# Performance work log

Measured on AMD Instinct MI355X. Metric: run time of the kernel, lower is better.

Reference implementation:

```python
"""Hybrid decoder layer stack (Hymba-style parallel head groups).

Each layer: macaron half-step SwiGLU FFN -> parallel token mixing (MLA head group
+ forgetting-attention head group sharing one combined input projection and one
output projection) -> macaron half-step SwiGLU FFN; pre-RMSNorm before every
sub-layer, per-head QK RMS normalisation inside both attention groups.
16 learned meta tokens are prepended (placed in their own leading partial block
of 128, left-padded with masked slots) and dropped from the output.

Inputs:  x (BATCH, SEQ, D_MODEL) float32, meta_tokens (N_META, D_MODEL),
         per-layer parameters stacked on a leading DEPTH axis.
Output:  (BATCH, SEQ, D_MODEL).
"""
import math
import jax, jax.numpy as jnp
from jax import lax
import numpy as np

D_MODEL = 1024
BATCH = 2
SEQ = 8192
DEPTH = 1

N_META = 16
BLOCK = 128
D_FF = 2816
EPS = 1e-6
NEG_INF = -1e30
MLA_HEADS = 8
MLA_Q_RANK = 256
MLA_KV_RANK = 128
MLA_NOPE_DIM = 64
MLA_ROPE_DIM = 32
MLA_QK_DIM = MLA_NOPE_DIM + MLA_ROPE_DIM
MLA_V_DIM = 64
ROPE_THETA = 10000.0
FOX_HEADS = 8
FOX_HEAD_DIM = 64
D_MIX = MLA_HEADS * MLA_V_DIM + FOX_HEADS * FOX_HEAD_DIM
IN_SPLITS = (MLA_Q_RANK, MLA_KV_RANK, MLA_ROPE_DIM, 3 * FOX_HEADS * FOX_HEAD_DIM, FOX_HEADS)
D_IN = sum(IN_SPLITS)


def rms_norm(x, g):
    xf = x.astype(jnp.float32)
    y = xf * lax.rsqrt(jnp.mean(xf * xf, axis=-1, keepdims=True) + EPS)
    return (y * g.astype(jnp.float32)).astype(x.dtype)


def swiglu(x, w_gate, w_up, w_down):
    return (jax.nn.silu(x @ w_gate) * (x @ w_up)) @ w_down


def rope(x, pos):
    half = x.shape[-1] // 2
    inv_freq = 1.0 / (ROPE_THETA ** (jnp.arange(half, dtype=jnp.float32) / half))
    ang = pos.astype(jnp.float32)[:, None] * inv_freq[None, :]
    cos = jnp.cos(ang)[None, :, None, :].astype(x.dtype)
    sin = jnp.sin(ang)[None, :, None, :].astype(x.dtype)
    x1, x2 = x[..., :half], x[..., half:]
    return jnp.concatenate([x1 * cos - x2 * sin, x2 * cos + x1 * sin], axis=-1)


def block_causal_attention(q, k, v, scale, key_valid, cum=None):
    """Causal softmax attention swept in BLOCK-query blocks.
    q, k: (B, L, H, dk); v: (B, L, H, dv); key_valid: (L,) bool;
    cum: optional (B, L, H) float32 cumulative log-forget, adds cum[t] - cum[s].
    Query block i reads the key prefix [0, (i+1)*BLOCK)."""
    L = q.shape[1]
    outs = []
    for i in range(L // BLOCK):
        q0, q1 = i * BLOCK, (i + 1) * BLOCK
        s = jnp.einsum('bqhd,bkhd->bhqk', q[:, q0:q1], k[:, :q1],
                       preferred_element_type=jnp.float32) * scale
        if cum is not None:
            cq = jnp.transpose(cum[:, q0:q1], (0, 2, 1))[:, :, :, None]
            ck = jnp.transpose(cum[:, :q1], (0, 2, 1))[:, :, None, :]
            s = s + (cq - ck)
        q_pos = q0 + jnp.arange(BLOCK)
        k_pos = jnp.arange(q1)
        mask = (k_pos[None, :] <= q_pos[:, None]) & key_valid[None, :q1]
        s = jnp.where(mask[None, None], s, NEG_INF)
        p = jax.nn.softmax(s, axis=-1).astype(v.dtype)
        outs.append(jnp.einsum('bhqk,bkhd->bqhd', p, v[:, :q1]))
    return jnp.concatenate(outs, axis=1)


def hybrid_mixer(u, pos, key_valid, w_in, g_cq, w_uq, g_ckv, w_ukv, g_q_mla, g_k_mla,
                 b_forget, g_q_fox, g_k_fox, w_out):
    B, L, _ = u.shape
    proj = u @ w_in
    offs = [int(o) for o in np.cumsum(IN_SPLITS)[:-1]]
    c_q, c_kv, k_pe, fox_qkv, f_logit = jnp.split(proj, offs, axis=-1)

    q = (rms_norm(c_q, g_cq) @ w_uq).reshape(B, L, MLA_HEADS, MLA_QK_DIM)
    q = rms_norm(q, g_q_mla)
    q = jnp.concatenate([q[..., :MLA_NOPE_DIM], rope(q[..., MLA_NOPE_DIM:], pos)], axis=-1)
    kv = (rms_norm(c_kv, g_ckv) @ w_ukv).reshape(B, L, MLA_HEADS, MLA_NOPE_DIM + MLA_V_DIM)
    k_nope, v = kv[..., :MLA_NOPE_DIM], kv[..., MLA_NOPE_DIM:]
    k_pe_b = jnp.broadcast_to(k_pe[:, :, None, :], (B, L, MLA_HEADS, MLA_ROPE_DIM))
    k = rms_norm(jnp.concatenate([k_nope, k_pe_b], axis=-1), g_k_mla)
    k = jnp.concatenate([k[..., :MLA_NOPE_DIM], rope(k[..., MLA_NOPE_DIM:], pos)], axis=-1)
    o_mla = block_causal_attention(q, k, v, 1.0 / math.sqrt(MLA_QK_DIM), key_valid)

    fq, fk, fv = jnp.split(fox_qkv.reshape(B, L, 3, FOX_HEADS, FOX_HEAD_DIM), 3, axis=2)
    fq = rms_norm(fq[:, :, 0], g_q_fox)
    fk = rms_norm(fk[:, :, 0], g_k_fox)
    fv = fv[:, :, 0]
    log_f = jax.nn.log_sigmoid(f_logit.astype(jnp.float32) + b_forget.astype(jnp.float32))
    cum = jnp.cumsum(log_f, axis=1)
    o_fox = block_causal_attention(fq, fk, fv, 1.0 / math.sqrt(FOX_HEAD_DIM), key_valid, cum)

    o = jnp.concatenate([o_mla.reshape(B, L, MLA_HEADS * MLA_V_DIM),
                         o_fox.reshape(B, L, FOX_HEADS * FOX_HEAD_DIM)], axis=-1)
    return o @ w_out


def setup_inputs(seed: int = 0) -> dict:
    key = jax.random.key(seed)
    ks = jax.random.split(key, 24)
    f32 = jnp.float32

    def nrm(k, shape, fan_in):
        return jax.random.normal(k, shape, f32) * (fan_in ** -0.5)

    def gain(k, n):
        return 1.0 + 0.02 * jax.random.normal(k, (DEPTH, n), f32)

    return {
        "x": jax.random.normal(ks[0], (BATCH, SEQ, D_MODEL), f32),
        "meta_tokens": jax.random.normal(ks[1], (N_META, D_MODEL), f32),
        "g_ffn1": gain(ks[2], D_MODEL),
        "w1_gate": nrm(ks[3], (DEPTH, D_MODEL, D_FF), D_MODEL),
        "w1_up": nrm(ks[4], (DEPTH, D_MODEL, D_FF), D_MODEL),
        "w1_down": nrm(ks[5], (DEPTH, D_FF, D_MODEL), D_FF),
        "g_mix": gain(ks[6], D_MODEL),
        "w_in": nrm(ks[7], (DEPTH, D_MODEL, D_IN), D_MODEL),
        "g_cq": gain(ks[8], MLA_Q_RANK),
        "w_uq": nrm(ks[9], (DEPTH, MLA_Q_RANK, MLA_HEADS * MLA_QK_DIM), MLA_Q_RANK),
        "g_ckv": gain(ks[10], MLA_KV_RANK),
        "w_ukv": nrm(ks[11], (DEPTH, MLA_KV_RANK, MLA_HEADS * (MLA_NOPE_DIM + MLA_V_DIM)), MLA_KV_RANK),
        "g_q_mla": gain(ks[12], MLA_QK_DIM),
        "g_k_mla": gain(ks[13], MLA_QK_DIM),
        "b_forget": jax.random.uniform(ks[14], (DEPTH, FOX_HEADS), f32, 1.0, 4.0),
        "g_q_fox": gain(ks[15], FOX_HEAD_DIM),
        "g_k_fox": gain(ks[16], FOX_HEAD_DIM),
        "w_out": nrm(ks[17], (DEPTH, D_MIX, D_MODEL), D_MIX),
        "g_ffn2": gain(ks[18], D_MODEL),
        "w2_gate": nrm(ks[19], (DEPTH, D_MODEL, D_FF), D_MODEL),
        "w2_up": nrm(ks[20], (DEPTH, D_MODEL, D_FF), D_MODEL),
        "w2_down": nrm(ks[21], (DEPTH, D_FF, D_MODEL), D_FF),
    }


def reference(x, meta_tokens, g_ffn1, w1_gate, w1_up, w1_down, g_mix, w_in, g_cq, w_uq,
              g_ckv, w_ukv, g_q_mla, g_k_mla, b_forget, g_q_fox, g_k_fox, w_out,
              g_ffn2, w2_gate, w2_up, w2_down):
    B = x.shape[0]
    pad = BLOCK - N_META
    meta = jnp.broadcast_to(meta_tokens.astype(x.dtype)[None], (B, N_META, D_MODEL))
    h = jnp.concatenate([jnp.zeros((B, pad, D_MODEL), x.dtype), meta, x], axis=1)
    L = h.shape[1]
    idx = jnp.arange(L)
    key_valid = idx >= pad
    pos = jnp.maximum(idx - pad, 0).astype(jnp.int32)
    for l in range(DEPTH):
        h = h + 0.5 * swiglu(rms_norm(h, g_ffn1[l]), w1_gate[l], w1_up[l], w1_down[l])
        h = h + hybrid_mixer(rms_norm(h, g_mix[l]), pos, key_valid, w_in[l], g_cq[l], w_uq[l],
                             g_ckv[l], w_ukv[l], g_q_mla[l], g_k_mla[l], b_forget[l],
                             g_q_fox[l], g_k_fox[l], w_out[l])
        h = h + 0.5 * swiglu(rms_norm(h, g_ffn2[l]), w2_gate[l], w2_up[l], w2_down[l])
    return h[:, BLOCK:]
```

## Files before the change

kernel.hip:

```cpp
#include <hip/hip_runtime.h>
#include <cstdint>
#include <cstdio>
#include <type_traits>

typedef unsigned short bf16_t;
typedef short bf16x8 __attribute__((ext_vector_type(8)));
typedef float f32x4 __attribute__((ext_vector_type(4)));
typedef unsigned u32x4 __attribute__((ext_vector_type(4)));
typedef unsigned u32x2 __attribute__((ext_vector_type(2)));

constexpr int NB = 2, T = 8192, D = 1024, FF = 2816, M = NB * T, NMETA = 16;
constexpr int PR = 64 + T;
constexpr int NPOS = 16 + T;
constexpr int DQM = 96, DFK = 80, DV = 64;
constexpr float EPS = 1e-6f;
constexpr float LOG2E = 1.4426950408889634f;
constexpr float C2F = 0.125f * LOG2E;
constexpr float C2M = 0.10206207261596577f * LOG2E;

constexpr size_t KiB = 1024, MiB = 1u << 20;
constexpr size_t WS_CTL = 0;
constexpr size_t WS_W1GU = 1 * MiB, WS_W1D = 12 * MiB, WS_W2GU = 18 * MiB, WS_W2D = 29 * MiB, WS_WIN = 35 * MiB, WS_WOUT = 39 * MiB;
constexpr size_t WS_WUQ = 41 * MiB, WS_WUKV = 41 * MiB + 512 * KiB, WS_ROPE = 42 * MiB;
constexpr size_t WS_META = 43 * MiB + 512 * KiB;
constexpr size_t WS_XN = 44 * MiB, WS_CQ = 76 * MiB, WS_CKV = 84 * MiB, WS_KPE = 88 * MiB, WS_LOGF = 90 * MiB, WS_CUM = 90 * MiB + 512 * KiB;
constexpr size_t WS_SSQ1 = 91 * MiB + 256 * KiB, WS_SSQ2 = 92 * MiB + 256 * KiB, WS_SSQCQ = 93 * MiB + 256 * KiB, WS_SSQCKV = 93 * MiB + 512 * KiB, WS_SSQKPE = 93 * MiB + 768 * KiB, WS_SSQQ = 94 * MiB;
constexpr size_t WS_HB = 95 * MiB;
constexpr size_t WS_FQ = 95 * MiB, WS_FK = 111 * MiB + 256 * KiB, WS_FV = 131 * MiB + 512 * KiB, WS_QM = 147 * MiB + 768 * KiB, WS_KM = 172 * MiB, WS_VM = 196 * MiB + 256 * KiB, WS_O = 212 * MiB + 512 * KiB;
constexpr size_t WS_END = 256 * MiB;
static_assert(WS_FQ + (size_t)NB * 8 * PR * 64 * 2 <= WS_FK && WS_FK + (size_t)NB * 8 * PR * DFK * 2 <= WS_FV && WS_FV + (size_t)NB * 8 * PR * 64 * 2 <= WS_QM, "ws map 1");
static_assert(WS_QM + (size_t)NB * 8 * PR * DQM * 2 <= WS_KM && WS_KM + (size_t)NB * 8 * PR * DQM * 2 <= WS_VM && WS_VM + (size_t)NB * 8 * PR * 64 * 2 <= WS_O && WS_O + (size_t)M * D * 2 <= WS_END, "ws map 2");
static_assert(WS_ROPE + (size_t)NPOS * 16 * 8 <= WS_META && WS_CUM + (size_t)NB * 8 * PR * 4 <= WS_SSQ1 && WS_HB + (size_t)M * FF * 2 <= WS_END, "ws map 3");
constexpr size_t MO_XNM = 0, MO_HB = 32 * KiB, MO_H = 128 * KiB, MO_XN = 192 * KiB, MO_SSQ1 = 224 * KiB, MO_CQ = 228 * KiB, MO_SSQCQ = 236 * KiB, MO_CKV = 237 * KiB, MO_SSQCKV = 241 * KiB,
                 MO_KPE = 242 * KiB, MO_SSQKPE = 244 * KiB, MO_LOGF = 245 * KiB, MO_SSQQ = 246 * KiB, MO_FKS = 256 * KiB, MO_FVS = 272 * KiB;

__device__ __forceinline__ float bf2f(bf16_t v) { return __uint_as_float((unsigned)v << 16); }
__device__ __forceinline__ unsigned f2bf(float f) { unsigned u = __float_as_uint(f); return (u + 0x7fffu + ((u >> 16) & 1u)) >> 16; }
__device__ __forceinline__ unsigned pk2(float lo, float hi) { return f2bf(lo) | (f2bf(hi) << 16); }
__device__ __forceinline__ float rsum16(float v) { v += __shfl_xor(v, 1); v += __shfl_xor(v, 2); v += __shfl_xor(v, 4); v += __shfl_xor(v, 8); return v; }
__device__ __forceinline__ float wave_sum(float v) {
#pragma unroll
    for (int o = 1; o < 64; o <<= 1) v += __shfl_xor(v, o);
    return v;
}
__device__ __forceinline__ float sum16f(const float* p) { const f32x4 a = ((const f32x4*)p)[0], b = ((const f32x4*)p)[1], c = ((const f32x4*)p)[2], d = ((const f32x4*)p)[3];
    return ((a[0] + a[1]) + (a[2] + a[3])) + ((b[0] + b[1]) + (b[2] + b[3])) + ((c[0] + c[1]) + (c[2] + c[3])) + ((d[0] + d[1]) + (d[2] + d[3])); }
__device__ __forceinline__ float sum4f(const float* p) { const f32x4 a = *(const f32x4*)p; return (a[0] + a[1]) + (a[2] + a[3]); }
__device__ __forceinline__ float silu_mul(float g, float u) { return g / (1.0f + __expf(-g)) * u; }
__device__ __forceinline__ float log_sigmoid(float x) { return fminf(x, 0.f) - 0.6931471805599453f * __builtin_amdgcn_logf(1.0f + __builtin_amdgcn_exp2f(-LOG2E * fabsf(x))); }

__host__ __device__ __forceinline__ int gu_row_gate(int c) { return 256 * (c >> 7) + (c & 127); }
__host__ __device__ __forceinline__ int rope_slot(int dd) { return 8 * ((dd & 15) >> 2) + 4 * (dd >> 4) + (dd & 3); }
__host__ __device__ __forceinline__ int win_row(int s) {
    if (s < 256) return s;
    if (s < 384) return 256 + (s - 256);
    if (s < 416) return 256 + 128 + rope_slot(s - 384);
    if (s < 1952) { const int i = s - 416, which = i >> 9, head = (i & 511) >> 6, d = i & 63; return 256 * (2 + which * 2 + (head >> 2)) + 128 * (d >> 5) + 32 * (head & 3) + (d & 31); }
    return 256 + 160 + (s - 1952);
}
__host__ __device__ __forceinline__ int wuq_row(int s) { const int h = s / 96, d = s % 96;
    if (d < 64) return 256 * (h >> 2) + 128 * (d >> 5) + 32 * (h & 3) + (d & 31);
    return 512 + 128 * (h & 1) + 32 * (h >> 1) + rope_slot(d - 64); }
__host__ __device__ __forceinline__ int wukv_row(int s) { const int h = s >> 7, d = s & 127;
    if (d < 64) return 256 * (h >> 2) + 128 * (d >> 5) + 32 * (h & 3) + (d & 31);
    const int e = d - 64; return 256 * (2 + (h >> 2)) + 128 * (e >> 5) + 32 * (h & 3) + (e & 31); }

struct KArgs { const float* in[22]; float* out; unsigned char* ws; };
struct RowSet {
    int nrows, meta;
    const bf16_t* XN1; const float* base1; bf16_t* HB; float* H; bf16_t* XN; float* SSQ1;
    bf16_t* CQ; float* SSQCQ; bf16_t* CKV; float* SSQCKV; float* KPE; float* SSQKPE; float* LOGF; float* SSQQ;
};
struct Ctx {
    const float *x, *meta, *g_ffn1, *w1g, *w1u, *w1d, *g_mix, *w_in, *g_cq, *w_uq, *g_ckv, *w_ukv, *g_q_mla, *g_k_mla, *b_forget, *g_q_fox, *g_k_fox, *w_out, *g_ffn2, *w2g, *w2u, *w2d;
    float* out; unsigned char* ws;
    bf16_t *W1GU, *W1D, *W2GU, *W2D, *WIN, *WOUT, *WUQ, *WUKV; float* ROPE;
    bf16_t *FQ, *FK, *FV, *QM, *KM, *VM, *O; float* CUM; float* SSQ2; bf16_t *MFK, *MFV;
    RowSet main, mt;
};
__device__ __forceinline__ Ctx make_ctx(const KArgs& a) {
    Ctx c;
    c.x = a.in[0]; c.meta = a.in[1]; c.g_ffn1 = a.in[2]; c.w1g = a.in[3]; c.w1u = a.in[4]; c.w1d = a.in[5]; c.g_mix = a.in[6]; c.w_in = a.in[7]; c.g_cq = a.in[8]; c.w_uq = a.in[9]; c.g_ckv = a.in[10];
    c.w_ukv = a.in[11]; c.g_q_mla = a.in[12]; c.g_k_mla = a.in[13]; c.b_forget = a.in[14]; c.g_q_fox = a.in[15]; c.g_k_fox = a.in[16]; c.w_out = a.in[17]; c.g_ffn2 = a.in[18]; c.w2g = a.in[19]; c.w2u = a.in[20]; c.w2d = a.in[21];
    c.out = a.out; c.ws = a.ws; unsigned char* ws = a.ws;
    c.W1GU = (bf16_t*)(ws + WS_W1GU); c.W1D = (bf16_t*)(ws + WS_W1D); c.W2GU = (bf16_t*)(ws + WS_W2GU); c.W2D = (bf16_t*)(ws + WS_W2D); c.WIN = (bf16_t*)(ws + WS_WIN); c.WOUT = (bf16_t*)(ws + WS_WOUT);
    c.WUQ = (bf16_t*)(ws + WS_WUQ); c.WUKV = (bf16_t*)(ws + WS_WUKV); c.ROPE = (float*)(ws + WS_ROPE);
    c.FQ = (bf16_t*)(ws + WS_FQ); c.FK = (bf16_t*)(ws + WS_FK); c.FV = (bf16_t*)(ws + WS_FV); c.QM = (bf16_t*)(ws + WS_QM); c.KM = (bf16_t*)(ws + WS_KM); c.VM = (bf16_t*)(ws + WS_VM); c.O = (bf16_t*)(ws + WS_O);
    c.CUM = (float*)(ws + WS_CUM); c.SSQ2 = (float*)(ws + WS_SSQ2);
    RowSet& m = c.main; m.nrows = M; m.meta = 0; m.XN1 = (bf16_t*)(ws + WS_XN); m.base1 = c.x; m.HB = (bf16_t*)(ws + WS_HB); m.H = a.out; m.XN = (bf16_t*)(ws + WS_XN); m.SSQ1 = (float*)(ws + WS_SSQ1);
    m.CQ = (bf16_t*)(ws + WS_CQ); m.SSQCQ = (float*)(ws + WS_SSQCQ); m.CKV = (bf16_t*)(ws + WS_CKV); m.SSQCKV = (float*)(ws + WS_SSQCKV); m.KPE = (float*)(ws + WS_KPE); m.SSQKPE = (float*)(ws + WS_SSQKPE);
    m.LOGF = (float*)(ws + WS_LOGF); m.SSQQ = (float*)(ws + WS_SSQQ);
    unsigned char* mw = ws + WS_META; RowSet& t = c.mt; t.nrows = NMETA; t.meta = 1; t.XN1 = (bf16_t*)(mw + MO_XNM); t.base1 = c.meta; t.HB = (bf16_t*)(mw + MO_HB); t.H = (float*)(mw + MO_H); t.XN = (bf16_t*)(mw + MO_XN);
    t.SSQ1 = (float*)(mw + MO_SSQ1); t.CQ = (bf16_t*)(mw + MO_CQ); t.SSQCQ = (float*)(mw + MO_SSQCQ); t.CKV = (bf16_t*)(mw + MO_CKV); t.SSQCKV = (float*)(mw + MO_SSQCKV); t.KPE = (float*)(mw + MO_KPE);
    t.SSQKPE = (float*)(mw + MO_SSQKPE); t.LOGF = (float*)(mw + MO_LOGF); t.SSQQ = (float*)(mw + MO_SSQQ);
    c.MFK = (bf16_t*)(mw + MO_FKS); c.MFV = (bf16_t*)(mw + MO_FVS);
    return c;
}
__device__ __forceinline__ size_t arow(int b, int h, int p) { return (size_t)((b * 8 + h) * PR + p); }
__device__ __forceinline__ size_t kaddr(int b, int h, int p, int d, int DK) { return ((size_t)((b * 8 + h) * PR + (p & ~63))) * DK + (size_t)((d >> 3) * 512 + (p & 63) * 8 + (d & 7)); }
__device__ __forceinline__ size_t vaddr(int b, int h, int p, int d) { return ((size_t)((b * 8 + h) * PR + (p & ~63))) * 64 + (size_t)((d >> 5) * 2048 + (p & 63) * 32 + (d & 31)); }

constexpr int TSCR = 32 * 68;
__device__ __forceinline__ void st_wt(bf16_t* p, bf16_t v) { __hip_atomic_store(p, v, __ATOMIC_RELAXED, __HIP_MEMORY_SCOPE_AGENT); }
__device__ __forceinline__ void st_wt(float* p, float v) { __hip_atomic_store(p, v, __ATOMIC_RELAXED, __HIP_MEMORY_SCOPE_AGENT); }
template <class MapF>
__device__ __forceinline__ void p0_transpose_item(const float* W, int K, int N, const float* gain, bf16_t* WT, MapF map, float* scr_, int item, int lane) {
    asm volatile("" : "+v"(lane));
    unsigned* scr = (unsigned*)scr_;
    const int nblk = (N + 63) / 64, kb = item / nblk, nb = item % nblk, k0 = 64 * kb, n0 = 64 * nb;
    const int x = lane & 15, kr = lane >> 4, nq = n0 + 4 * x;
    f32x4 e[8], o[8];
#pragma unroll
    for (int j = 0; j < 8; ++j) { const int k = k0 + 8 * j + 2 * kr;
        if (nq < N) { e[j] = *(const f32x4*)(W + (size_t)k * N + nq); o[j] = *(const f32x4*)(W + (size_t)(k + 1) * N + nq); } else { e[j] = (f32x4){0.f, 0.f, 0.f, 0.f}; o[j] = e[j]; } }
#pragma unroll
    for (int j = 0; j < 8; ++j) { const int k = k0 + 8 * j + 2 * kr; float ge = 1.f, go = 1.f; if (gain) { ge = gain[k]; go = gain[k + 1]; }
        u32x4 p; p.x = pk2(e[j].x * ge, o[j].x * go); p.y = pk2(e[j].y * ge, o[j].y * go); p.z = pk2(e[j].z * ge, o[j].z * go); p.w = pk2(e[j].w * ge, o[j].w * go);
        *(u32x4*)(scr + (4 * j + kr) * 68 + 4 * x) = p; }
    asm volatile("s_waitcnt vmcnt(0) lgkmcnt(0)" ::: "memory");
    const int c = lane >> 3;
#pragma unroll
    for (int j = 0; j < 8; ++j) { const int n = (lane & 7) + 8 * j; if (n0 + n < N) { const unsigned* t = scr + (4 * c) * 68 + n;
        const u32x4 v = {t[0], t[68], t[136], t[204]};
        *(u32x4*)(WT + (size_t)map(n0 + n) * K + k0 + 8 * c) = v; } }
    asm volatile("s_waitcnt vmcnt(0) lgkmcnt(0)" ::: "memory");
}
struct MapId { __device__ int operator()(int n) const { return n; } };
struct MapGate { __device__ int operator()(int n) const { return gu_row_gate(n); } };
struct MapUp { __device__ int operator()(int n) const { return gu_row_gate(n) + 128; } };
struct MapWin { __device__ int operator()(int n) const { return win_row(n); } };
struct MapWuq { __device__ int operator()(int n) const { return wuq_row(n); } };
struct MapWukv { __device__ int operator()(int n) const { return wukv_row(n); } };

__device__ __constant__ double INV_FREQ[16] = {1.0, 0.5623413251903491, 0.31622776601683794, 0.1778279410038923, 0.1, 0.05623413251903491, 0.03162277660168379, 0.01778279410038923,
                                               0.01, 0.005623413251903491, 0.0031622776601683794, 0.0017782794100389228, 0.001, 0.0005623413251903491, 0.00031622776601683794, 0.00017782794100389227};
__device__ __forceinline__ void sincos_d(double x, float& s, float& c) {
    const double k = rint(x * 0.15915494309189535); const double r = fma(-k, 6.283185307179586, x) - k * 2.4492935982947064e-16; const double r2 = r * r;
    double ss = 1.0 / 15511210043330985984000000.0, cc = 1.0 / 620448401733239439360000.0;
    const double sf[12] = {1.0 / 25852016738884976640000.0, 1.0 / 51090942171709440000.0, 1.0 / 121645100408832000.0, 1.0 / 355687428096000.0, 1.0 / 1307674368000.0, 1.0 / 6227020800.0, 1.0 / 39916800.0,
                           1.0 / 362880.0, 1.0 / 5040.0, 1.0 / 120.0, 1.0 / 6.0, 1.0};
    const double cf[12] = {1.0 / 1124000727777607680000.0, 1.0 / 2432902008176640000.0, 1.0 / 6402373705728000.0, 1.0 / 20922789888000.0, 1.0 / 87178291200.0, 1.0 / 479001600.0, 1.0 / 3628800.0,
                           1.0 / 40320.0, 1.0 / 720.0, 1.0 / 24.0, 1.0 / 2.0, 1.0};
#pragma unroll
    for (int i = 0; i < 12; ++i) { ss = fma(-ss, r2, sf[i]); cc = fma(-cc, r2, cf[i]); }
    s = (float)(ss * r); c = (float)cc;
}
__device__ __forceinline__ void rms_row_to_bf16(const float* xrow, bf16_t* orow, int lane) {
    const f32x4* xr = (const f32x4*)xrow + lane; f32x4 v[4]; float s = 0.f;
#pragma unroll
    for (int j = 0; j < 4; ++j) { v[j] = xr[64 * j]; s += (v[j].x * v[j].x + v[j].y * v[j].y) + (v[j].z * v[j].z + v[j].w * v[j].w); }
    const float rstd = 1.0f / sqrtf(wave_sum(s) * (1.f / D) + EPS);
    unsigned long long* o8 = (unsigned long long*)orow + lane;
#pragma unroll
    for (int j = 0; j < 4; ++j) o8[64 * j] = (unsigned long long)pk2(v[j].x * rstd, v[j].y * rstd) | ((unsigned long long)pk2(v[j].z * rstd, v[j].w * rstd) << 32);
}
__device__ __forceinline__ void rms_row2_to_bf16(const float* x0, const float* x1, bf16_t* o0, bf16_t* o1, int lane) {
    const f32x4* xa = (const f32x4*)x0 + lane; const f32x4* xb = (const f32x4*)x1 + lane; f32x4 va[4], vb[4]; float sa = 0.f, sb = 0.f;
#pragma unroll
    for (int j = 0; j < 4; ++j) { va[j] = xa[64 * j]; vb[j] = xb[64 * j]; }
#pragma unroll
    for (int j = 0; j < 4; ++j) { sa += (va[j].x * va[j].x + va[j].y * va[j].y) + (va[j].z * va[j].z + va[j].w * va[j].w); sb += (vb[j].x * vb[j].x + vb[j].y * vb[j].y) + (vb[j].z * vb[j].z + vb[j].w * vb[j].w); }
    const float ra = 1.0f / sqrtf(wave_sum(sa) * (1.f / D) + EPS), rb = 1.0f / sqrtf(wave_sum(sb) * (1.f / D) + EPS);
    unsigned long long* pa = (unsigned long long*)o0 + lane; unsigned long long* pb = (unsigned long long*)o1 + lane;
#pragma unroll
    for (int j = 0; j < 4; ++j) { pa[64 * j] = (unsigned long long)pk2(va[j].x * ra, va[j].y * ra) | ((unsigned long long)pk2(va[j].z * ra, va[j].w * ra) << 32);
                                  pb[64 * j] = (unsigned long long)pk2(vb[j].x * rb, vb[j].y * rb) | ((unsigned long long)pk2(vb[j].z * rb, vb[j].w * rb) << 32); }
}
template <int NR> __device__ __forceinline__ void rms_rows_load(const float* x, const int (&r)[NR], f32x4 (&v)[NR][4], int lane) {
#pragma unroll
    for (int i = 0; i < NR; ++i) { const f32x4* p = (const f32x4*)(x + (size_t)r[i] * D) + lane;
#pragma unroll
        for (int j = 0; j < 4; ++j) v[i][j] = p[64 * j]; }
}
template <int NR> __device__ __forceinline__ void rms_rows_finish(bf16_t* out, const int (&r)[NR], const f32x4 (&v)[NR][4], int lane) {
#pragma unroll
    for (int i = 0; i < NR; ++i) { float s = 0.f;
#pragma unroll
        for (int j = 0; j < 4; ++j) s += (v[i][j].x * v[i][j].x + v[i][j].y * v[i][j].y) + (v[i][j].z * v[i][j].z + v[i][j].w * v[i][j].w);
        const float rs = 1.0f / sqrtf(wave_sum(s) * (1.f / D) + EPS); unsigned long long* po = (unsigned long long*)(out + (size_t)r[i] * D) + lane;
#pragma unroll
        for (int j = 0; j < 4; ++j) po[64 * j] = (unsigned long long)pk2(v[i][j].x * rs, v[i][j].y * rs) | ((unsigned long long)pk2(v[i][j].z * rs, v[i][j].w * rs) << 32); }
}
constexpr int I_GU = (D / 64) * (FF / 64), I_DN = (FF / 64) * (D / 64), I_IN = (D / 64) * ((1960 + 63) / 64), I_OUT = (D / 64) * (D / 64), I_UQ = (256 / 64) * (768 / 64), I_UKV = (128 / 64) * (1024 / 64);
__device__ __forceinline__ void p0_prologue(const Ctx& C, float* scr, int gw, int gwi, int NGW, int lane) {
    const bool fast = NGW * 8 == M;
    f32x4 va[2][4]; const int ra[2] = {gw, gw + M / 2};
    if (fast) rms_rows_load<2>(C.x, ra, va, lane);
    for (int it = gwi; it < 2 * I_GU + I_DN + I_IN; it += NGW) {
        int r = it;
        if (r < I_GU) { p0_transpose_item(C.w1g, D, FF, C.g_ffn1, C.W1GU, MapGate(), scr, r, lane); continue; } r -= I_GU;
        if (r < I_GU) { p0_transpose_item(C.w1u, D, FF, C.g_ffn1, C.W1GU, MapUp(), scr, r, lane); continue; } r -= I_GU;
        if (r < I_DN) { p0_transpose_item(C.w1d, FF, D, nullptr, C.W1D, MapId(), scr, r, lane); continue; } r -= I_DN;
        p0_transpose_item(C.w_in, D, 1960, C.g_mix, C.WIN, MapWin(), scr, r, lane);
    }
    for (int i = gw * 64 + lane; i < 88 * 128; i += NGW * 64) { const int row = 256 + 168 + i / 128, ch = i % 128; *(u32x4*)(C.WIN + (size_t)row * D + ch * 8) = (u32x4){0u, 0u, 0u, 0u}; }
    if (fast) { f32x4 vb[4][4], vc[2][4]; const int rb[4] = {gw + NGW, gw + NGW + M / 2, gw + 2 * NGW, gw + 2 * NGW + M / 2}, rc[2] = {gw + 3 * NGW, gw + 3 * NGW + M / 2};
        rms_rows_load<4>(C.x, rb, vb, lane); rms_rows_finish<2>((bf16_t*)C.main.XN1, ra, va, lane);
        rms_rows_load<2>(C.x, rc, vc, lane); rms_rows_finish<4>((bf16_t*)C.main.XN1, rb, vb, lane); rms_rows_finish<2>((bf16_t*)C.main.XN1, rc, vc, lane); }
    else for (int m = gw; m < M / 2; m += NGW) rms_row2_to_bf16(C.x + (size_t)m * D, C.x + (size_t)(m + M / 2) * D, (bf16_t*)C.main.XN1 + (size_t)m * D, (bf16_t*)C.main.XN1 + (size_t)(m + M / 2) * D, lane);
    for (int m = gw; m < NMETA; m += NGW) rms_row_to_bf16(C.meta + (size_t)m * D, (bf16_t*)C.mt.XN1 + (size_t)m * D, lane);
    for (int i = gw * 64 + lane; i < NPOS * 16; i += NGW * 64) { const int pos = i >> 4, f = i & 15; float s, c; sincos_d((double)pos * INV_FREQ[f], s, c); C.ROPE[2 * i] = c; C.ROPE[2 * i + 1] = s; }
}
template <int PART> __device__ __forceinline__ void p0_late(const Ctx& C, float* scr, int gw, int NGW, int lane) {
    if (PART == 0) {
        for (int it = gw; it < I_OUT + I_UQ + I_UKV; it += NGW) {
            int r = it;
            if (r < I_OUT) { p0_transpose_item(C.w_out, D, D, nullptr, C.WOUT, MapId(), scr, r, lane); continue; } r -= I_OUT;
            if (r < I_UQ) { p0_transpose_item(C.w_uq, 256, 768, C.g_cq, C.WUQ, MapWuq(), scr, r, lane); continue; } r -= I_UQ;
            p0_transpose_item(C.w_ukv, 128, 1024, C.g_ckv, C.WUKV, MapWukv(), scr, r, lane);
        }
    } else {
        for (int it = gw; it < 2 * I_GU + I_DN; it += NGW) {
            int r = it;
            if (r < I_GU) { p0_transpose_item(C.w2g, D, FF, C.g_ffn2, C.W2GU, MapGate(), scr, r, lane); continue; } r -= I_GU;
            if (r < I_GU) { p0_transpose_item(C.w2u, D, FF, C.g_ffn2, C.W2GU, MapUp(), scr, r, lane); continue; } r -= I_GU;
            p0_transpose_item(C.w2d, FF, D, nullptr, C.W2D, MapId(), scr, r, lane);
        }
    }
}

template <int NT, int UNR>
__device__ __forceinline__ void wg_gemm16_steps(const bf16_t* ap, const bf16_t* const (&bp)[NT], int k0, f32x4 (&acc)[NT]) {
    bf16x8 a[UNR], b[UNR][NT];
#pragma unroll
    for (int u = 0; u < UNR; ++u) { a[u] = *(const bf16x8*)(ap + k0 + 32 * u);
#pragma unroll
        for (int t = 0; t < NT; ++t) b[u][t] = *(const bf16x8*)(bp[t] + k0 + 32 * u); }
#pragma unroll
    for (int u = 0; u < UNR; ++u)
#pragma unroll
        for (int t = 0; t < NT; ++t) acc[t] = __builtin_amdgcn_mfma_f32_16x16x32_bf16(a[u], b[u][t], acc[t], 0, 0, 0);
}
template <int NT, int NSPLIT, int UNR>
__device__ __forceinline__ void wg_gemm16(const bf16_t* ap, const bf16_t* const (&bp)[NT], int K, f32x4 (&acc)[NT], int wave, int lane, float* red) {
    const int ksl = K / NSPLIT, kb = wave * ksl, ke = kb + ksl;
    if (wave < NSPLIT) {
        int k0 = kb;
        for (; k0 + 32 * UNR <= ke; k0 += 32 * UNR) wg_gemm16_steps<NT, UNR>(ap, bp, k0, acc);
        { const int r = (ke - k0) >> 5;
          if (UNR > 3 && r == 3) wg_gemm16_steps<NT, 3>(ap, bp, k0, acc); else if (UNR > 2 && r == 2) wg_gemm16_steps<NT, 2>(ap, bp, k0, acc); else for (; k0 < ke; k0 += 32) wg_gemm16_steps<NT, 1>(ap, bp, k0, acc); }
#pragma unroll
        for (int t = 0; t < NT; ++t) *(f32x4*)(red + (size_t)((wave * NT + t) * 64 + lane) * 4) = acc[t];
    }
    __syncthreads();
    if (wave == 0) {
#pragma unroll
        for (int t = 0; t < NT; ++t) { f32x4 sum = *(const f32x4*)(red + (size_t)(t * 64 + lane) * 4);
#pragma unroll
            for (int w = 1; w < NSPLIT; ++w) sum += *(const f32x4*)(red + (size_t)((w * NT + t) * 64 + lane) * 4);
            acc[t] = sum; asm volatile("" ::: "memory"); }
    }
}
__device__ __forceinline__ void task_gateup(const bf16_t* A, const bf16_t* Wgu, const float* ssq, bf16_t* HB, int task, int lane, int wave, float* red) {
    asm volatile("" : "+v"(lane));
    const int ncb = FF / 16, rg = task / ncb, cb = task % ncb, c = lane & 15, q = lane >> 4, hc = cb * 16 + c;
    const bf16_t* ap = A + (size_t)(rg * 16 + c) * D + 8 * q;
    const bf16_t* g0 = Wgu + (size_t)gu_row_gate(hc) * D + 8 * q;
    const bf16_t* const bp[2] = {g0, g0 + (size_t)128 * D};
    f32x4 acc[2]; acc[0] = (f32x4){0.f, 0.f, 0.f, 0.f}; acc[1] = acc[0];
    wg_gemm16<2, 8, 4>(ap, bp, D, acc, wave, lane, red); if (wave != 0) return;
#pragma unroll
    for (int i = 0; i < 4; ++i) { const int row = rg * 16 + 4 * q + i; const float rs = ssq ? 1.0f / sqrtf(sum16f(ssq + (size_t)row * 16) * (1.f / D) + EPS) : 1.f;
        st_wt(HB + (size_t)row * FF + hc, (bf16_t)f2bf(silu_mul(acc[0][i] * rs, acc[1][i] * rs))); }
}
__device__ __forceinline__ void task_down(const bf16_t* A, int K, const bf16_t* Wt, const float* base, float* out, float scale, bf16_t* XN, float* SSQ, int task, int lane, int wave, float* red) {
    asm volatile("" : "+v"(lane));
    const int rg = task >> 4, cb = task & 15, c = lane & 15, q = lane >> 4;
    const bf16_t* ap = A + (size_t)(rg * 16 + c) * K + 8 * q;
    const bf16_t* b0 = Wt + (size_t)(cb * 64 + c) * K + 8 * q;
    const bf16_t* const bp[4] = {b0, b0 + (size_t)16 * K, b0 + (size_t)32 * K, b0 + (size_t)48 * K};
    f32x4 acc[4];
#pragma unroll
    for (int t = 0; t < 4; ++t) acc[t] = (f32x4){0.f, 0.f, 0.f, 0.f};
    wg_gemm16<4, 8, 4>(ap, bp, K, acc, wave, lane, red); if (wave != 0) return;
#pragma unroll
    for (int i = 0; i < 4; ++i) { const int row = rg * 16 + 4 * q + i; float sq = 0.f;
#pragma unroll
        for (int t = 0; t < 4; ++t) { const size_t o = (size_t)row * D + cb * 64 + t * 16 + c; const float v = base[o] + scale * acc[t][i]; st_wt(out + o, v); if (XN) st_wt(XN + o, (bf16_t)f2bf(v)); sq += v * v; }
        sq = rsum16(sq); if (SSQ && c == 0) st_wt(SSQ + (size_t)row * 16 + cb, sq); }
}
__device__ __forceinline__ void task_win(const Ctx& C, const RowSet& R, int rg, int job, int lane, int wave, float* red) {
    asm volatile("" : "+v"(lane));
    const int c = lane & 15, q = lane >> 4;
    const bf16_t* ap = R.XN + (size_t)(rg * 16 + c) * D + 8 * q;
    if (job == 0) {
        const bf16_t* bp[8];
#pragma unroll
        for (int t = 0; t < 8; ++t) bp[t] = C.WIN + (size_t)win_row(256 + 16 * t + c) * D + 8 * q;
        f32x4 acc[8];
#pragma unroll
        for (int t = 0; t < 8; ++t) acc[t] = (f32x4){0.f, 0.f, 0.f, 0.f};
        wg_gemm16<8, 8, 2>(ap, bp, D, acc, wave, lane, red); if (wave != 0) return;
#pragma unroll
        for (int i = 0; i < 4; ++i) { const int row = rg * 16 + 4 * q + i; const float rs = 1.0f / sqrtf(sum16f(R.SSQ1 + (size_t)row * 16) * (1.f / D) + EPS); float sq = 0.f;
#pragma unroll
            for (int t = 0; t < 8; ++t) { const float v = acc[t][i] * rs; sq += v * v; R.CKV[(size_t)row * 128 + 16 * t + c] = (bf16_t)f2bf(v); }
            sq = rsum16(sq); if (c == 0) *(f32x4*)(R.SSQCKV + (size_t)row * 4) = (f32x4){sq, 0.f, 0.f, 0.f}; }
    } else if (job == 1) {
        const bf16_t* bp[3];
#pragma unroll
        for (int t = 0; t < 2; ++t) bp[t] = C.WIN + (size_t)win_row(384 + 16 * t + c) * D + 8 * q;
        bp[2] = C.WIN + (size_t)(c < 8 ? win_row(1952 + c) : 256 + 168 + c) * D + 8 * q;
        f32x4 acc[3];
#pragma unroll
        for (int t = 0; t < 3; ++t) acc[t] = (f32x4){0.f, 0.f, 0.f, 0.f};
        wg_gemm16<3, 8, 4>(ap, bp, D, acc, wave, lane, red); if (wave != 0) return;
#pragma unroll
        for (int i = 0; i < 4; ++i) { const int row = rg * 16 + 4 * q + i; const float rs = 1.0f / sqrtf(sum16f(R.SSQ1 + (size_t)row * 16) * (1.f / D) + EPS); float sp = 0.f;
#pragma unroll
            for (int t = 0; t < 2; ++t) { const float v = acc[t][i] * rs; sp += v * v; R.KPE[(size_t)row * 32 + 16 * t + c] = v; }
            sp = rsum16(sp); if (c == 0) R.SSQKPE[row] = sp;
            if (c < 8) R.LOGF[(size_t)row * 8 + c] = log_sigmoid(acc[2][i] * rs + C.b_forget[c]); }
    } else {
        const int which = 1 + ((job - 2) >> 3), h = (job - 2) & 7;
        const bf16_t* bp[4];
#pragma unroll
        for (int t = 0; t < 4; ++t) bp[t] = C.WIN + (size_t)win_row(416 + which * 512 + h * 64 + 16 * t + c) * D + 8 * q;
        f32x4 acc[4];
#pragma unroll
        for (int t = 0; t < 4; ++t) acc[t] = (f32x4){0.f, 0.f, 0.f, 0.f};
        wg_gemm16<4, 8, 4>(ap, bp, D, acc, wave, lane, red); if (wave != 0) return;
#pragma unroll
        for (int i = 0; i < 4; ++i) { const int row = rg * 16 + 4 * q + i; const float rs = 1.0f / sqrtf(sum16f(R.SSQ1 + (size_t)row * 16) * (1.f / D) + EPS); float sq = 0.f; float v[4];
#pragma unroll
            for (int t = 0; t < 4; ++t) { v[t] = acc[t][i] * rs; sq += v[t] * v[t]; }
            sq = rsum16(sq); const float r = 1.0f / sqrtf(sq * (1.f / 64.f) + EPS);
#pragma unroll
            for (int t = 0; t < 4; ++t) { const int d = 16 * t + c;
                if (which == 1) C.MFK[(row * 8 + h) * 64 + d] = (bf16_t)f2bf(v[t] * r * C.g_k_fox[d]);
                else C.MFV[(row * 8 + h) * 64 + d] = (bf16_t)f2bf(v[t]); } }
    }
}
__device__ __forceinline__ void task_uqkv(const Ctx& C, const RowSet& R, int task, int lane, int wave, float* red) {
    asm volatile("" : "+v"(lane));
    const int rg = task >> 4, job = task & 15, h = job & 7, c = lane & 15, q = lane >> 4;
    int rows[4];
#pragma unroll
    for (int i = 0; i < 4; ++i) rows[i] = rg * 16 + 4 * q + i;
    {
        const bf16_t* ap = R.CKV + (size_t)(rg * 16 + c) * 128 + 8 * q;
        const bf16_t* bp[8];
#pragma unroll
        for (int t = 0; t < 8; ++t) bp[t] = C.WUKV + (size_t)wukv_row(h * 128 + 16 * t + c) * 128 + 8 * q;
        f32x4 acc[8];
#pragma unroll
        for (int t = 0; t < 8; ++t) acc[t] = (f32x4){0.f, 0.f, 0.f, 0.f};
        wg_gemm16<8, 4, 1>(ap, bp, 128, acc, wave, lane, red); if (wave != 0) return;
#pragma unroll
        for (int i = 0; i < 4; ++i) { const int row = rows[i]; const float rs = 1.0f / sqrtf(sum4f(R.SSQCKV + (size_t)row * 4) * (1.f / 128.f) + EPS);
            float v[8], s0 = 0.f;
#pragma unroll
            for (int t = 0; t < 8; ++t) { v[t] = acc[t][i] * rs; if (t < 4) s0 += v[t] * v[t]; }
            s0 = rsum16(s0); const float rk = 1.0f / sqrtf((s0 + R.SSQKPE[row]) * (1.f / 96.f) + EPS);
            const int p = R.meta ? 48 + row : 64 + (row & (T - 1)); const int b0 = R.meta ? 0 : row >> 13, b1 = R.meta ? 2 : b0 + 1;
            const float cs = C.ROPE[(size_t)(p - 48) * 32 + 2 * c], sn = C.ROPE[(size_t)(p - 48) * 32 + 2 * c + 1];
            const float x1 = R.KPE[(size_t)row * 32 + c] * rk * C.g_k_mla[64 + c], x2 = R.KPE[(size_t)row * 32 + 16 + c] * rk * C.g_k_mla[80 + c];
            for (int b = b0; b < b1; ++b) {
#pragma unroll
                for (int t = 0; t < 4; ++t) { C.KM[kaddr(b, h, p, 16 * t + c, DQM)] = (bf16_t)f2bf(v[t] * rk * C.g_k_mla[16 * t + c]); C.VM[vaddr(b, h, p, 16 * t + c)] = (bf16_t)f2bf(v[4 + t]); }
                C.KM[kaddr(b, h, p, 64 + c, DQM)] = (bf16_t)f2bf(x1 * cs - x2 * sn); C.KM[kaddr(b, h, p, 80 + c, DQM)] = (bf16_t)f2bf(x2 * cs + x1 * sn); } }
    }
}


namespace pg8 {
#define PG8_LAS __attribute__((address_space(3)))
typedef unsigned short bf16_t;
typedef short bf16x8 __attribute__((ext_vector_type(8)));
typedef float f32x4 __attribute__((ext_vector_type(4)));
typedef unsigned u32x4 __attribute__((ext_vector_type(4)));
constexpr int BM = 256, BK = 64, HALF = 128, HTB = HALF * BK * 2  , STAGE_BYTES = 8 * HTB, NXCD = 8, WGM = 8;

__host__ __device__ __forceinline__ int lds_byte(int r, int c) { const int st = (r >> 4) * 2 + (c >> 5), rr = r & 15, cc = c & 31, ob = rr * 64 + cc * 2; return st * 1024 + (ob ^ (((ob >> 9) & 1) << 5)); }
__host__ __device__ __forceinline__ void stage_rc(int b, int& R, int& C) { const int st = b / 1024, sb = b % 1024, swz = sb ^ (((sb >> 9) & 1) << 5); R = (st >> 1) * 16 + swz / 64; C = (st & 1) * 32 + (swz % 64) / 2; }
__host__ __device__ __forceinline__ int perm32(int rho) { const int n = rho >> 4, i = rho & 15; return 8 * (i >> 2) + 4 * n + (i & 3); }

struct Unit { int pm, pn, idx; };
struct Gemm { const bf16_t* A; const bf16_t* Bt; int M, N, K, lda; };

struct StaticOrder {
    int nM, nN, nwg, G, c, off, cnt;
    __host__ __device__ void init(int M, int N, int G_, int c_) { nM = M / BM; nN = N / BM; nwg = nM * nN; G = G_; c = c_; off = 0; cnt = 1 << 20; }
    __host__ __device__ bool next(int i, Unit& u) const {
        if (i >= cnt) return false; i += off;
        const long L = (long)i * G + c; if (L >= nwg) return false;
        int wgid = (int)L; { const int q = nwg / NXCD, r = nwg % NXCD, xcd = wgid % NXCD, off = wgid / NXCD; wgid = (xcd < r ? xcd * (q + 1) : r * (q + 1) + (xcd - r) * q) + off; }
        const int nig = WGM * nN, gid = wgid / nig, fm = gid * WGM, gsz = (nM - fm) < WGM ? (nM - fm) : WGM;
        u.pm = fm + ((wgid % nig) % gsz); u.pn = (wgid % nig) / gsz; u.idx = i; return true;
    }
    __device__ __forceinline__ void a_ready(const Unit&) const {}
    __device__ __forceinline__ void done(const Unit&) const {}
};
__device__ __forceinline__ unsigned cvt_pk_bf16(float lo, float hi) { unsigned r; asm volatile("v_cvt_pk_bf16_f32 %0, %1, %2" : "=v"(r) : "v"(lo), "v"(hi)); return r; }
typedef float f32x2 __attribute__((ext_vector_type(2)));
template <class Epi, class Sched, bool ALIGN_EPI = false, bool SP2 = false>
__device__ __forceinline__ void gemm_phase(PG8_LAS unsigned char* lds, const Gemm g, const Sched& S, const Epi& E, const int tid) {
    const int wid = __builtin_amdgcn_readfirstlane(tid >> 6), lane = tid & 63, wr = wid >> 2, wc = wid & 3, fr = lane & 15, fq = lane >> 4;
    const int K = g.K, nt = K / BK;
    unsigned voffA[2], voffB[2];
#pragma unroll
    for (int i = 0; i < 2; ++i) { int R, C; stage_rc(tid * 16 + i * 8192, R, C); const int Rb = Epi::PERM ? ((R & ~31) + perm32(R & 31)) : R;
        voffA[i] = (unsigned)(R * g.lda + C) * 2u; voffB[i] = (unsigned)(Rb * K + C) * 2u; }
    const size_t kstep = (size_t)(BK * 2);
    const size_t hstep = (size_t)HALF * K * 2, hstepA = (size_t)HALF * g.lda * 2;
    const size_t tstep = 2 * hstep, tstepA = 2 * hstepA;
    const unsigned ldsw = (unsigned)wid * 1024u;
    const int aoff = lds_byte(wr * 64 + fr, fq * 8), boff = lds_byte(wc * 32 + fr, fq * 8);
#define PG8_SA(b, h) (((b) * 2 + (h)) * HTB)
#define PG8_SB(b, h) ((4 + (b) * 2 + (h)) * HTB)
#define PG8_STAGE(bufoff, gbase, voff) do { _Pragma("unroll") for (int _i = 0; _i < 2; ++_i) \
        __builtin_amdgcn_global_load_lds((const unsigned*)((const char*)(gbase) + (voff)[_i]), (PG8_LAS unsigned*)(lds + (bufoff) + ldsw + _i * 8192), 16, 0, 0); } while (0)
#define PG8_LDA(dst, b, h) do { _Pragma("unroll") for (int m = 0; m < 4; ++m) _Pragma("unroll") for (int k = 0; k < 2; ++k) dst[m][k] = *(const PG8_LAS bf16x8*)(lds + PG8_SA(b, h) + aoff + m * 2048 + k * 1024); } while (0)
#define PG8_LDB(dst, b, h) do { _Pragma("unroll") for (int n = 0; n < 2; ++n) _Pragma("unroll") for (int k = 0; k < 2; ++k) dst[n][k] = *(const PG8_LAS bf16x8*)(lds + PG8_SB(b, h) + boff + n * 2048 + k * 1024); } while (0)
#define PG8_MMA(ai, bj, At, Bt) do { __builtin_amdgcn_s_setprio(1); _Pragma("unroll") for (int m = 0; m < 4; ++m) _Pragma("unroll") for (int n = 0; n < 2; ++n) _Pragma("unroll") for (int k = 0; k < 2; ++k) \
        acc[ai][bj][m][n] = __builtin_amdgcn_mfma_f32_16x16x32_bf16(Bt[n][k], At[m][k], acc[ai][bj][m][n], 0, 0, 0); __builtin_amdgcn_s_setprio(0); } while (0)
#define PG8_WAIT_V(n) asm volatile("s_waitcnt vmcnt(" #n ")" ::: "memory")
#define PG8_WAIT_L(n) asm volatile("s_waitcnt lgkmcnt(" #n ")" ::: "memory")
#define PG8_BAR __builtin_amdgcn_s_barrier()
#define PG8_SCHED __builtin_amdgcn_sched_barrier(0)
    Unit cur, nxt; int ui = 0;
    if (!S.next(0, cur)) return;
    f32x4 acc[2][2][4][2];
#pragma unroll
    for (int a = 0; a < 2; ++a)
#pragma unroll
        for (int b = 0; b < 2; ++b)
#pragma unroll
            for (int m = 0; m < 4; ++m)
#pragma unroll
                for (int n = 0; n < 2; ++n) acc[a][b][m][n] = (f32x4){0.f, 0.f, 0.f, 0.f};
    if constexpr (Epi::HAS_INIT) E.init(acc, cur, wr, wc, fr, fq);
    bf16x8 At[4][2], B0[2][2], B1[2][2];
    const char* cA = (const char*)g.A + (size_t)cur.pm * tstepA; const char* cB = (const char*)g.Bt + (size_t)cur.pn * tstep;
    S.a_ready(cur);
    if constexpr (SP2) {
        PG8_STAGE(PG8_SB(0, 0), cB, voffB); PG8_STAGE(PG8_SB(0, 1), cB + hstep, voffB); PG8_STAGE(PG8_SA(0, 0), cA, voffA); PG8_STAGE(PG8_SA(0, 1), cA + hstepA, voffA);
        if (wr == 1) PG8_BAR;
        PG8_WAIT_V(2); PG8_BAR;
        PG8_STAGE(PG8_SB(1, 0), cB + kstep, voffB); PG8_STAGE(PG8_SA(1, 0), cA + kstep, voffA); PG8_STAGE(PG8_SB(1, 1), cB + hstep + kstep, voffB);
        PG8_WAIT_V(6); PG8_BAR;
    } else {
        PG8_STAGE(PG8_SB(0, 0), cB, voffB); PG8_STAGE(PG8_SA(0, 0), cA, voffA); PG8_STAGE(PG8_SB(0, 1), cB + hstep, voffB); PG8_STAGE(PG8_SA(0, 1), cA + hstepA, voffA);
        if (wr == 1) PG8_BAR;
        PG8_WAIT_V(4); PG8_BAR;
        PG8_STAGE(PG8_SB(1, 0), cB + kstep, voffB); PG8_STAGE(PG8_SA(1, 0), cA + kstep, voffA); PG8_STAGE(PG8_SB(1, 1), cB + hstep + kstep, voffB);
        PG8_WAIT_V(6); PG8_BAR;
    }
    for (;;) {
        const bool has_next = S.next(ui + 1, nxt);
        const char* nA = has_next ? (const char*)g.A + (size_t)nxt.pm * tstepA : cA; const char* nB = has_next ? (const char*)g.Bt + (size_t)nxt.pn * tstep : cB;
        for (int t = 0; t < nt; t += 2) {
            const bool last = (t == nt - 2);
            const char* a1 = cA + (size_t)(t + 1) * kstep;
            const char* a2 = last ? nA : cA + (size_t)(t + 2) * kstep; const char* b2 = last ? nB : cB + (size_t)(t + 2) * kstep;
            const char* a3 = a2 + kstep; const char* b3 = b2 + kstep;
            if (last && has_next) S.a_ready(nxt);
            if constexpr (SP2) {
            PG8_LDB(B0, 0, 0); PG8_LDB(B1, 0, 1); PG8_SCHED; PG8_LDA(At, 0, 0); PG8_STAGE(PG8_SA(1, 1), a1 + hstepA, voffA);
            PG8_WAIT_V(8); PG8_WAIT_L(0); PG8_BAR; PG8_MMA(0, 0, At, B0); PG8_MMA(0, 1, At, B1); PG8_BAR; PG8_SCHED;
            PG8_LDA(At, 0, 1); PG8_STAGE(PG8_SB(0, 0), b2, voffB); PG8_STAGE(PG8_SB(0, 1), b2 + hstep, voffB); PG8_STAGE(PG8_SA(0, 0), a2, voffA);
            PG8_WAIT_V(8); PG8_WAIT_L(0); PG8_BAR; PG8_MMA(1, 0, At, B0); PG8_MMA(1, 1, At, B1); PG8_BAR; PG8_SCHED;
            PG8_LDB(B0, 1, 0); PG8_LDB(B1, 1, 1); PG8_SCHED; PG8_LDA(At, 1, 0); PG8_STAGE(PG8_SA(0, 1), a2 + hstepA, voffA);
            PG8_WAIT_V(8); PG8_WAIT_L(0); PG8_BAR; PG8_MMA(0, 0, At, B0); PG8_MMA(0, 1, At, B1); PG8_BAR; PG8_SCHED;
            PG8_LDA(At, 1, 1); PG8_STAGE(PG8_SB(1, 0), b3, voffB); PG8_STAGE(PG8_SB(1, 1), b3 + hstep, voffB); PG8_STAGE(PG8_SA(1, 0), a3, voffA);
            PG8_WAIT_V(8); PG8_WAIT_L(0); PG8_BAR; PG8_MMA(1, 0, At, B0); PG8_MMA(1, 1, At, B1); PG8_BAR; PG8_SCHED;
            } else {
            PG8_LDB(B0, 0, 0); PG8_SCHED; PG8_LDA(At, 0, 0); PG8_STAGE(PG8_SA(1, 1), a1 + hstepA, voffA);
            PG8_WAIT_L(8); PG8_BAR; PG8_WAIT_L(0); PG8_MMA(0, 0, At, B0); PG8_BAR; PG8_SCHED;
            PG8_LDB(B1, 0, 1); PG8_STAGE(PG8_SB(0, 0), b2, voffB);
            PG8_BAR; PG8_WAIT_L(0); PG8_MMA(0, 1, At, B1); PG8_BAR;
            PG8_LDA(At, 0, 1); PG8_STAGE(PG8_SA(0, 0), a2, voffA);
            PG8_BAR; PG8_WAIT_L(0); PG8_MMA(1, 0, At, B0); PG8_BAR; PG8_SCHED;
            PG8_STAGE(PG8_SB(0, 1), b2 + hstep, voffB);
            PG8_WAIT_V(6); PG8_BAR; PG8_MMA(1, 1, At, B1); PG8_BAR;
            PG8_LDB(B0, 1, 0); PG8_SCHED; PG8_LDA(At, 1, 0); PG8_STAGE(PG8_SA(0, 1), a2 + hstepA, voffA);
            PG8_WAIT_L(8); PG8_BAR; PG8_WAIT_L(0); PG8_MMA(0, 0, At, B0); PG8_BAR; PG8_SCHED;
            PG8_LDB(B1, 1, 1); PG8_STAGE(PG8_SB(1, 0), b3, voffB);
            PG8_BAR; PG8_WAIT_L(0); PG8_MMA(0, 1, At, B1); PG8_BAR;
            PG8_LDA(At, 1, 1); PG8_STAGE(PG8_SA(1, 0), a3, voffA);
            PG8_BAR; PG8_WAIT_L(0); PG8_MMA(1, 0, At, B0); PG8_BAR; PG8_SCHED;
            PG8_STAGE(PG8_SB(1, 1), b3 + hstep, voffB);
            PG8_WAIT_V(6); PG8_BAR; PG8_MMA(1, 1, At, B1); PG8_BAR;
            }
        }
        if constexpr (ALIGN_EPI) { if (wr == 0) PG8_BAR; }
        if constexpr (!Epi::AFTER_DRAIN) { E(acc, cur, wr, wc, fr, fq); S.done(cur); }
        if (!has_next) break;
#pragma unroll
        for (int a = 0; a < 2; ++a)
#pragma unroll
            for (int b = 0; b < 2; ++b)
#pragma unroll
                for (int m = 0; m < 4; ++m)
#pragma unroll
                    for (int n = 0; n < 2; ++n) acc[a][b][m][n] = (f32x4){0.f, 0.f, 0.f, 0.f};
        if constexpr (Epi::HAS_INIT) E.init(acc, nxt, wr, wc, fr, fq);
        cur = nxt; cA = nA; cB = nB; ++ui;
        if constexpr (ALIGN_EPI) { if (wr == 1) PG8_BAR; }
    }
    PG8_WAIT_V(0);
    if constexpr (!ALIGN_EPI) { if (wr == 0) PG8_BAR; }
    PG8_BAR;
    if constexpr (Epi::AFTER_DRAIN) { E.fused(acc, cur, wr, wc, fr, fq, lds, wid, lane); S.done(cur); }
#undef PG8_SA
#undef PG8_SB
#undef PG8_STAGE
#undef PG8_LDA
#undef PG8_LDB
#undef PG8_MMA
#undef PG8_WAIT_V
#undef PG8_WAIT_L
#undef PG8_BAR
#undef PG8_SCHED
}
}

namespace pg8 {
__device__ __forceinline__ float fq_sum(float v) { v += __shfl_xor(v, 16); v += __shfl_xor(v, 32); return v; }
__device__ __forceinline__ u32x4 pack8(const f32x4& a, const f32x4& b) { u32x4 w; w.x = cvt_pk_bf16(a[0], a[1]); w.y = cvt_pk_bf16(a[2], a[3]); w.z = cvt_pk_bf16(b[0], b[1]); w.w = cvt_pk_bf16(b[2], b[3]); return w; }
__device__ __forceinline__ f32x4 silu4(const f32x4& g, const f32x4& u) { f32x4 o;
#pragma unroll
    for (int j = 0; j < 4; ++j) o[j] = g[j] * __builtin_amdgcn_rcpf(1.0f + __builtin_amdgcn_exp2f(-LOG2E * g[j])) * u[j];
    return o; }

template <int NP> __device__ __forceinline__ void rs_rows(const float* ssq, int row0, int fq, float inv_n, float (&rs)[2][4]) {
    f32x4 t[2][4];
#pragma unroll
    for (int ai = 0; ai < 2; ++ai)
#pragma unroll
        for (int m = 0; m < 4; ++m) t[ai][m] = *(const f32x4*)(ssq + (size_t)(row0 + ai * HALF + m * 16) * NP + (NP == 16 ? 4 * fq : 0));
#pragma unroll
    for (int ai = 0; ai < 2; ++ai)
#pragma unroll
        for (int m = 0; m < 4; ++m) { float v = (t[ai][m][0] + t[ai][m][1]) + (t[ai][m][2] + t[ai][m][3]); if (NP == 16) v = fq_sum(v); rs[ai][m] = __builtin_amdgcn_rsqf(v * inv_n + EPS); }
}
struct EpiSwiglu {
    static constexpr bool PERM = true, AFTER_DRAIN = false, HAS_INIT = false;
    bf16_t* HB; const PG8_LAS float* rs_lds;
    __device__ __forceinline__ void operator()(const f32x4 (&acc)[2][2][4][2], const Unit& u, int wr, int wc, int fr, int fq) const {
        const int col0 = u.pn * 128 + wc * 32 + 8 * fq, row0 = u.pm * BM + wr * 64 + fr;
        float rs[2][4];
#pragma unroll
        for (int ai = 0; ai < 2; ++ai)
#pragma unroll
            for (int m = 0; m < 4; ++m) rs[ai][m] = rs_lds ? rs_lds[u.idx * BM + ai * HALF + wr * 64 + m * 16 + fr] : 1.f;
#pragma unroll
        for (int ai = 0; ai < 2; ++ai)
#pragma unroll
            for (int m = 0; m < 4; ++m) { const int row = row0 + ai * HALF + m * 16; const float r = rs[ai][m];
                const f32x4 h0 = silu4(acc[ai][0][m][0] * r, acc[ai][1][m][0] * r), h1 = silu4(acc[ai][0][m][1] * r, acc[ai][1][m][1] * r);
                *(u32x4*)(HB + (size_t)row * FF + col0) = pack8(h0, h1); }
    }
};
template <class Sched> __device__ __forceinline__ void rs_table_fill(const float* ssq, const Sched& S, PG8_LAS float* table, int tid) {
    Unit u; int n = 0; while (S.next(n, u)) ++n;
    for (int e = tid; e < n * BM; e += 512) { S.next(e >> 8, u); table[e] = 1.0f / sqrtf(sum16f(ssq + (size_t)(u.pm * BM + (e & 255)) * 16) * (1.f / D) + EPS); }
    __syncthreads();
}
template <int HALF_SCALE, int BASE_BF16> struct EpiResid {
    static constexpr bool PERM = true, AFTER_DRAIN = false, HAS_INIT = true;
    const void* base; float* out; bf16_t* XN; float* SSQ;
    __device__ __forceinline__ void init(f32x4 (&acc)[2][2][4][2], const Unit& u, int wr, int wc, int fr, int fq) const {
        const int col0 = u.pn * BM + wc * 32 + 8 * fq; const float inv = HALF_SCALE ? 2.0f : 1.0f;
#pragma unroll
        for (int ai = 0; ai < 2; ++ai)
#pragma unroll
            for (int m = 0; m < 4; ++m) { const int row = u.pm * BM + ai * HALF + wr * 64 + m * 16 + fr;
#pragma unroll
                for (int bj = 0; bj < 2; ++bj) { const size_t o = (size_t)row * D + col0 + bj * HALF;
                    if (BASE_BF16) { const u32x4 w = *(const u32x4*)((const bf16_t*)base + o);
                        acc[ai][bj][m][0] = (f32x4){__uint_as_float(w.x << 16), __uint_as_float(w.x & 0xffff0000u), __uint_as_float(w.y << 16), __uint_as_float(w.y & 0xffff0000u)} * inv;
                        acc[ai][bj][m][1] = (f32x4){__uint_as_float(w.z << 16), __uint_as_float(w.z & 0xffff0000u), __uint_as_float(w.w << 16), __uint_as_float(w.w & 0xffff0000u)} * inv; }
                    else { acc[ai][bj][m][0] = *(const f32x4*)((const float*)base + o) * inv; acc[ai][bj][m][1] = *(const f32x4*)((const float*)base + o + 4) * inv; } } }
    }
    __device__ __forceinline__ void operator()(const f32x4 (&acc)[2][2][4][2], const Unit& u, int wr, int wc, int fr, int fq) const {
        const int col0 = u.pn * BM + wc * 32 + 8 * fq; const float scale = HALF_SCALE ? 0.5f : 1.0f;
#pragma unroll
        for (int ai = 0; ai < 2; ++ai)
#pragma unroll
            for (int m = 0; m < 4; ++m) { const int row = u.pm * BM + ai * HALF + wr * 64 + m * 16 + fr; float sq = 0.f;
#pragma unroll
                for (int bj = 0; bj < 2; ++bj) { const size_t o = (size_t)row * D + col0 + bj * HALF;
                    const f32x4 v0 = acc[ai][bj][m][0] * scale, v1 = acc[ai][bj][m][1] * scale;
                    if (out) { *(f32x4*)(out + o) = v0; *(f32x4*)(out + o + 4) = v1; }
                    if (XN) *(u32x4*)(XN + o) = pack8(v0, v1);
                    sq += (v0[0] * v0[0] + v0[1] * v0[1]) + (v0[2] * v0[2] + v0[3] * v0[3]) + (v1[0] * v1[0] + v1[1] * v1[1]) + (v1[2] * v1[2] + v1[3] * v1[3]); }
                if (SSQ) { sq = fq_sum(sq); if (fq == 0) SSQ[(size_t)row * 16 + u.pn * 4 + wc] = sq; } }
    }
};
struct EpiWin {
    static constexpr bool PERM = true, AFTER_DRAIN = false, HAS_INIT = false;
    Ctx C; const PG8_LAS float* rs_lds; const PG8_LAS float* gt;
    __device__ __forceinline__ void operator()(const f32x4 (&acc)[2][2][4][2], const Unit& u, int wr, int wc, int fr, int fq) const {
        const RowSet& R = C.main; const int pn = u.pn;
        f32x4 bfg[2]; if (pn == 1) { bfg[0] = *(const f32x4*)(C.b_forget); bfg[1] = *(const f32x4*)(C.b_forget + 4); }
        float rsr[2][4];
#pragma unroll
        for (int ai = 0; ai < 2; ++ai)
#pragma unroll
            for (int m = 0; m < 4; ++m) rsr[ai][m] = rs_lds[u.idx * BM + ai * HALF + wr * 64 + m * 16 + fr];
#pragma unroll
        for (int ai = 0; ai < 2; ++ai)
#pragma unroll
            for (int m = 0; m < 4; ++m) { const int row = u.pm * BM + ai * HALF + wr * 64 + m * 16 + fr; const float rs = rsr[ai][m];
                f32x4 v[2][2];
#pragma unroll
                for (int bj = 0; bj < 2; ++bj)
#pragma unroll
                    for (int n = 0; n < 2; ++n) v[bj][n] = acc[ai][bj][m][n] * rs;
                float sq[2];
#pragma unroll
                for (int bj = 0; bj < 2; ++bj) sq[bj] = (v[bj][0][0] * v[bj][0][0] + v[bj][0][1] * v[bj][0][1]) + (v[bj][0][2] * v[bj][0][2] + v[bj][0][3] * v[bj][0][3]) +
                                                        (v[bj][1][0] * v[bj][1][0] + v[bj][1][1] * v[bj][1][1]) + (v[bj][1][2] * v[bj][1][2] + v[bj][1][3] * v[bj][1][3]);
                if (pn == 0) {
#pragma unroll
                    for (int bj = 0; bj < 2; ++bj) *(u32x4*)(R.CQ + (size_t)row * 256 + bj * HALF + wc * 32 + 8 * fq) = pack8(v[bj][0], v[bj][1]);
                    const float s = fq_sum(sq[0] + sq[1]); if (fq == 0) R.SSQCQ[(size_t)row * 4 + wc] = s;
                } else if (pn == 1) {
                    *(u32x4*)(R.CKV + (size_t)row * 128 + wc * 32 + 8 * fq) = pack8(v[0][0], v[0][1]);
                    const float s = fq_sum(sq[0]); if (fq == 0) R.SSQCKV[(size_t)row * 4 + wc] = s;
                    if (wc == 0) { *(f32x4*)(R.KPE + (size_t)row * 32 + 4 * fq) = v[1][0]; *(f32x4*)(R.KPE + (size_t)row * 32 + 16 + 4 * fq) = v[1][1];
                        const float sp = fq_sum(sq[1]); if (fq == 0) R.SSQKPE[row] = sp; }
                    if (wc == 1 && fq == 0) { f32x4 l0, l1;
#pragma unroll
                        for (int j = 0; j < 4; ++j) { l0[j] = log_sigmoid(v[1][0][j] + bfg[0][j]); l1[j] = log_sigmoid(v[1][1][j] + bfg[1][j]); }
                        *(f32x4*)(R.LOGF + (size_t)row * 8) = l0; *(f32x4*)(R.LOGF + (size_t)row * 8 + 4) = l1; }
                } else {
                    const int which = (pn - 2) >> 1, h = ((pn - 2) & 1) * 4 + wc; const int b = row >> 13, p = 64 + (row & (T - 1));
                    if (which < 2) { const float r = __builtin_amdgcn_rsqf(fq_sum(sq[0] + sq[1]) * (1.f / 64.f) + EPS) * (which == 0 ? C2F : 1.f); const PG8_LAS float* g = gt + (which == 0 ? 0 : 64);
#pragma unroll
                        for (int bj = 0; bj < 2; ++bj) { v[bj][0] = v[bj][0] * *(const PG8_LAS f32x4*)(g + 32 * bj + 8 * fq) * r; v[bj][1] = v[bj][1] * *(const PG8_LAS f32x4*)(g + 32 * bj + 8 * fq + 4) * r; } }
#pragma unroll
                    for (int bj = 0; bj < 2; ++bj) { bf16_t* dst = (which == 0) ? C.FQ + arow(b, h, p) * 64 + 32 * bj + 8 * fq : (which == 1) ? C.FK + kaddr(b, h, p, 32 * bj + 8 * fq, DFK) : C.FV + vaddr(b, h, p, 32 * bj + 8 * fq);
                        *(u32x4*)dst = pack8(v[bj][0], v[bj][1]); }
                }
                if (m & 1) asm volatile("" ::: "memory"); }
    }
};
struct EpiUq {
    static constexpr bool PERM = true, AFTER_DRAIN = false, HAS_INIT = false;
    const PG8_LAS float* g_q_mla; const float* SSQCQ; float* SSQQ; bf16_t* QM; const float* ROPE;
    __device__ __forceinline__ void operator()(const f32x4 (&acc)[2][2][4][2], const Unit& u, int wr, int wc, int fr, int fq) const {
        const int pn = u.pn;
        float rsr[2][4]; rs_rows<4>(SSQCQ, u.pm * BM + wr * 64 + fr, fq, 1.f / 256.f, rsr);
#pragma unroll
        for (int ai = 0; ai < 2; ++ai)
#pragma unroll
            for (int m = 0; m < 4; ++m) { const int row = u.pm * BM + ai * HALF + wr * 64 + m * 16 + fr; const float rs = rsr[ai][m];
                const int b = row >> 13, p = 64 + (row & (T - 1));
                if (pn < 2) { const int h = pn * 4 + wc; bf16_t* dst = QM + arow(b, h, p) * DQM; float sq = 0.f;
#pragma unroll
                    for (int bj = 0; bj < 2; ++bj) { const f32x4 v0 = acc[ai][bj][m][0] * rs, v1 = acc[ai][bj][m][1] * rs;
                        sq += (v0[0] * v0[0] + v0[1] * v0[1]) + (v0[2] * v0[2] + v0[3] * v0[3]) + (v1[0] * v1[0] + v1[1] * v1[1]) + (v1[2] * v1[2] + v1[3] * v1[3]);
                        const f32x4 g0 = *(const PG8_LAS f32x4*)(g_q_mla + 32 * bj + 8 * fq), g1 = *(const PG8_LAS f32x4*)(g_q_mla + 32 * bj + 8 * fq + 4);
                        *(u32x4*)(dst + 32 * bj + 8 * fq) = pack8(v0 * g0, v1 * g1); }
                    sq = fq_sum(sq); if (fq == 0) SSQQ[(size_t)row * 16 + 2 * h] = sq;
                } else { const float* rp = ROPE + ((size_t)(p - 48) * 16 + 4 * fq) * 2; const f32x4 t0 = *(const f32x4*)rp, t1 = *(const f32x4*)(rp + 4);
                    const f32x4 cs = {t0[0], t0[2], t1[0], t1[2]}, sn = {t0[1], t0[3], t1[1], t1[3]};
                    const f32x4 g0 = *(const PG8_LAS f32x4*)(g_q_mla + 64 + 4 * fq), g1 = *(const PG8_LAS f32x4*)(g_q_mla + 80 + 4 * fq);
#pragma unroll
                    for (int bj = 0; bj < 2; ++bj) { const int h = 2 * wc + bj; const f32x4 v0 = acc[ai][bj][m][0] * rs, v1 = acc[ai][bj][m][1] * rs;
                        float sq = (v0[0] * v0[0] + v0[1] * v0[1]) + (v0[2] * v0[2] + v0[3] * v0[3]) + (v1[0] * v1[0] + v1[1] * v1[1]) + (v1[2] * v1[2] + v1[3] * v1[3]);
                        sq = fq_sum(sq); if (fq == 0) SSQQ[(size_t)row * 16 + 2 * h + 1] = sq;
                        const f32x4 y1 = v0 * g0, y2 = v1 * g1; const f32x4 o1 = y1 * cs - y2 * sn, o2 = y2 * cs + y1 * sn;
                        bf16_t* dst = QM + arow(b, h, p) * DQM; u32x2 w1, w2; w1.x = cvt_pk_bf16(o1[0], o1[1]); w1.y = cvt_pk_bf16(o1[2], o1[3]); w2.x = cvt_pk_bf16(o2[0], o2[1]); w2.y = cvt_pk_bf16(o2[2], o2[3]);
                        *(u32x2*)(dst + 64 + 4 * fq) = w1; *(u32x2*)(dst + 80 + 4 * fq) = w2; } }
                if (m & 1) asm volatile("" ::: "memory"); }
    }
};
struct EpiUkv {
    static constexpr bool PERM = true, AFTER_DRAIN = false, HAS_INIT = false;
    const PG8_LAS float* g_k_mla; const float* SSQCKV; const float* SSQKPE; const float* KPE; bf16_t* KM; bf16_t* VM; const float* ROPE;
    __device__ __forceinline__ void operator()(const f32x4 (&acc)[2][2][4][2], const Unit& u, int wr, int wc, int fr, int fq) const {
        const int pn = u.pn, h = (pn & 1) * 4 + wc;
        float rsr[2][4]; rs_rows<4>(SSQCKV, u.pm * BM + wr * 64 + fr, fq, 1.f / 128.f, rsr);
#pragma unroll
        for (int ai = 0; ai < 2; ++ai)
#pragma unroll
            for (int m = 0; m < 4; ++m) { const int row = u.pm * BM + ai * HALF + wr * 64 + m * 16 + fr; const float rs = rsr[ai][m];
                const int b = row >> 13, p = 64 + (row & (T - 1));
                if (pn < 2) { float sq = 0.f;
#pragma unroll
                    for (int bj = 0; bj < 2; ++bj)
#pragma unroll
                        for (int n = 0; n < 2; ++n) { const f32x4 v = acc[ai][bj][m][n] * rs; sq += (v[0] * v[0] + v[1] * v[1]) + (v[2] * v[2] + v[3] * v[3]); }
                    const float rk = __builtin_amdgcn_rsqf((fq_sum(sq) + SSQKPE[row]) * (1.f / 96.f) + EPS); const float rr = rs * rk;
#pragma unroll
                    for (int bj = 0; bj < 2; ++bj) { const f32x4 g0 = *(const PG8_LAS f32x4*)(g_k_mla + 32 * bj + 8 * fq), g1 = *(const PG8_LAS f32x4*)(g_k_mla + 32 * bj + 8 * fq + 4);
                        *(u32x4*)(KM + kaddr(b, h, p, 32 * bj + 8 * fq, DQM)) = pack8(acc[ai][bj][m][0] * g0 * rr, acc[ai][bj][m][1] * g1 * rr); }
                    const float* rp = ROPE + ((size_t)(p - 48) * 16 + 4 * fq) * 2; const f32x4 t0 = *(const f32x4*)rp, t1 = *(const f32x4*)(rp + 4);
                    const f32x4 cs = {t0[0], t0[2], t1[0], t1[2]}, sn = {t0[1], t0[3], t1[1], t1[3]};
                    const f32x4 y1 = *(const f32x4*)(KPE + (size_t)row * 32 + 4 * fq) * *(const PG8_LAS f32x4*)(g_k_mla + 64 + 4 * fq) * rk, y2 = *(const f32x4*)(KPE + (size_t)row * 32 + 16 + 4 * fq) * *(const PG8_LAS f32x4*)(g_k_mla + 80 + 4 * fq) * rk;
                    const f32x4 o1 = y1 * cs - y2 * sn, o2 = y2 * cs + y1 * sn; u32x2 w1, w2; w1.x = cvt_pk_bf16(o1[0], o1[1]); w1.y = cvt_pk_bf16(o1[2], o1[3]); w2.x = cvt_pk_bf16(o2[0], o2[1]); w2.y = cvt_pk_bf16(o2[2], o2[3]);
                    *(u32x2*)(KM + kaddr(b, h, p, 64 + 4 * fq, DQM)) = w1; *(u32x2*)(KM + kaddr(b, h, p, 80 + 4 * fq, DQM)) = w2;
                } else {
#pragma unroll
                    for (int bj = 0; bj < 2; ++bj) *(u32x4*)(VM + vaddr(b, h, p, 32 * bj + 8 * fq)) = pack8(acc[ai][bj][m][0] * rs, acc[ai][bj][m][1] * rs); }
                if (m & 1) asm volatile("" ::: "memory"); }
    }
};
}


namespace att {
typedef short s16x4 __attribute__((ext_vector_type(4)));
typedef float f32x16 __attribute__((ext_vector_type(16)));
constexpr int NW = 8, QBLK = 32, QB = QBLK * NW, KVBLK = 64;
constexpr int KSLOT = 12288, NKSLOT = 4, VSLOT = 8192, NVSLOT = 3;
constexpr int LDS_K = 0, LDS_V = NKSLOT * KSLOT, LDS_WS = LDS_V + NVSLOT * VSLOT, LDS_OST = LDS_WS + NW * 256, LDS_BYTES = LDS_OST + NW * 4096;
__device__ __forceinline__ int crow(int r, int hi) { return (r & 3) + 8 * (r >> 2) + 4 * hi; }
#define SBAR() __builtin_amdgcn_sched_barrier(0)
__device__ __forceinline__ void cmask(f32x16& p0, f32x16& p1, int jb, int qrel, int hi) {
    const float NEG = -INFINITY; const int kb = 64 * jb + 4 * hi;
#pragma unroll
    for (int r = 0; r < 16; ++r) { const int kv = kb + (r & 3) + 8 * (r >> 2); if (kv > qrel) p0[r] = NEG; if (kv + 32 > qrel) p1[r] = NEG; }
}
__device__ __forceinline__ void glds16(const void* gsrc, unsigned lds_dst) { unsigned keep;
    asm volatile("s_mov_b32 %0, m0\n\ts_mov_b32 m0, %2\n\ts_nop 0\n\tglobal_load_lds_dwordx4 %1, off\n\ts_mov_b32 m0, %0" : "=&s"(keep) : "v"(gsrc), "s"(lds_dst) : "memory"); }
typedef float f32x2_t __attribute__((ext_vector_type(2))); typedef __bf16 bf16x2_t __attribute__((ext_vector_type(2)));
__device__ __forceinline__ unsigned cvtpk_s(float lo, float hi) { f32x2_t v = {lo, hi}; bf16x2_t b = __builtin_convertvector(v, bf16x2_t); return __builtin_bit_cast(unsigned, b); }
#define WAIT_BAR(N) asm volatile("s_waitcnt vmcnt(" #N ") lgkmcnt(0)\n\ts_barrier" ::: "memory")
typedef __attribute__((address_space(3))) const char* lds_cptr;
typedef short v4i16_t __attribute__((ext_vector_type(4)));
#define LDSV8(p) (*(const __attribute__((address_space(3))) bf16x8*)(p))
__device__ __forceinline__ void kload2(bf16x8* kf, lds_cptr kp, int j) { kf[2 * j] = LDSV8(kp + j * 2048); kf[2 * j + 1] = LDSV8(kp + j * 2048 + 512); }
__device__ __forceinline__ s16x4 vtr(lds_cptr p) { return __builtin_bit_cast(s16x4, __builtin_amdgcn_ds_read_tr16_b64_v4i16((__attribute__((address_space(3))) v4i16_t*)p)); }
#define MX3(a, b, c) __builtin_fmaxf(__builtin_fmaxf((a), (b)), (c))
__device__ __forceinline__ float rowmax(const f32x16& p0, const f32x16& p1) {
    float a = MX3(p0[0], p0[1], p1[0]), b = MX3(p0[2], p0[3], p1[1]); a = MX3(a, p1[2], p1[3]);
#pragma unroll
    for (int r = 4; r < 16; r += 4) { a = MX3(a, p0[r], p0[r + 1]); b = MX3(b, p0[r + 2], p0[r + 3]); a = MX3(a, p1[r], p1[r + 1]); b = MX3(b, p1[r + 2], p1[r + 3]); }
    float m = __builtin_fmaxf(a, b); auto rr = __builtin_amdgcn_permlane32_swap(__float_as_uint(m), __float_as_uint(m), false, false);
    return __builtin_fmaxf(__uint_as_float(rr[0]), __uint_as_float(rr[1])); }
__device__ __forceinline__ void pv(f32x16* o, int vb, bf16x8 pa0, bf16x8 pa1, bf16x8 pa2, bf16x8 pa3) {
#pragma unroll
    for (int d0 = 0; d0 < 2; ++d0) { s16x4 lo[4], hi[4];
#pragma unroll
        for (int ks = 0; ks < 4; ++ks) {
            asm volatile("ds_read_b64_tr_b16 %0,%1 offset:%c2" : "=&v"(lo[ks]) : "v"(vb), "i"(d0 * 4096 + ks * 1024) : "memory");
            asm volatile("ds_read_b64_tr_b16 %0,%1 offset:%c2" : "=&v"(hi[ks]) : "v"(vb), "i"(d0 * 4096 + ks * 1024 + 512) : "memory"); }
        asm volatile("s_waitcnt lgkmcnt(0)" ::: "memory"); SBAR();
#define PK(k) (bf16x8){lo[k][0], lo[k][1], lo[k][2], lo[k][3], hi[k][0], hi[k][1], hi[k][2], hi[k][3]}
        o[d0] = __builtin_amdgcn_mfma_f32_32x32x16_bf16(pa0, PK(0), o[d0], 0, 0, 0);
        o[d0] = __builtin_amdgcn_mfma_f32_32x32x16_bf16(pa1, PK(1), o[d0], 0, 0, 0);
        o[d0] = __builtin_amdgcn_mfma_f32_32x32x16_bf16(pa2, PK(2), o[d0], 0, 0, 0);
        o[d0] = __builtin_amdgcn_mfma_f32_32x32x16_bf16(pa3, PK(3), o[d0], 0, 0, 0);
#undef PK
    }
}
#ifndef ATTN_STORE16
#define ATTN_STORE16(p, v) (*(u32x4*)(p) = (v))
#endif
#define MFMA32(a, b, c) __builtin_amdgcn_mfma_f32_32x32x16_bf16(a, b, c, 0, 0, 0)
template <int NKS, bool FOX, int THRL>
__device__ __forceinline__ void attn_unit(int b, int h, int qb, const bf16_t* Qb, const bf16_t* __restrict__ Kb, const bf16_t* __restrict__ Vb, const float* aux, bf16_t* O, int ocol, char* shm, float m0, int tb) {
    constexpr int DK = NKS * 16, NX = NKS * 2 - 8;
    int tid = threadIdx.x; asm volatile("" : "+v"(tid));
    const int lane = tid & 63, r32 = lane & 31, hi = lane >> 5; const int wid = __builtin_amdgcn_readfirstlane(tid >> 6);
    const size_t hb = (size_t)(b * 8 + h) * PR; const int q0 = qb * QB;
    if (wid >= 4) __builtin_amdgcn_s_setprio(1);
    const bf16_t* Kh = Kb + (hb + (size_t)(64 * tb)) * DK; const bf16_t* Vh = Vb + (hb + (size_t)(64 * tb)) * 64;
    const unsigned lds0 = (unsigned)(uintptr_t)shm;
    float* wsf = (float*)(shm + LDS_WS) + wid * 64;
    const bf16_t* ksrc1 = Kh + wid * 512 + lane * 8;
    const bf16_t* ksrc2 = Kh + 4096 + wid * NX * 64 + lane * 8;
    const bf16_t* vsrc = Vh + wid * 512 + lane * 8;
    const unsigned kdst1 = lds0 + LDS_K + wid * 1024, kdst2 = lds0 + LDS_K + 8192 + wid * NX * 128, vdst = lds0 + LDS_V + wid * 1024;
    const bool x2 = lane < NX * 8;
#define DMA_K(t, slot) do { glds16(ksrc1 + (size_t)(t) * KVBLK * DK, (unsigned)__builtin_amdgcn_readfirstlane(kdst1 + (slot))); if (x2) glds16(ksrc2 + (size_t)(t) * KVBLK * DK, (unsigned)__builtin_amdgcn_readfirstlane(kdst2 + (slot))); } while (0)
#define DMA_V(t, slot) glds16(vsrc + (size_t)(t) * KVBLK * 64, (unsigned)__builtin_amdgcn_readfirstlane(vdst + (slot)))
    const int vb0 = (int)(lds0 + LDS_V) + ((lane >> 4) & 1) * 32 + (lane & 3) * 8 + (4 * hi + ((lane & 15) >> 2)) * 64;
    bf16x8 kf[12];
    const lds_cptr shm3 = (lds_cptr)shm; const lds_cptr kp0 = shm3 + LDS_K + hi * 1024 + r32 * 16; const lds_cptr vp0 = shm3 + LDS_V + ((lane >> 4) & 1) * 32 + (lane & 3) * 8 + (4 * hi + ((lane & 15) >> 2)) * 64;
    const int NT = 4 * qb + 5 - tb;
    DMA_K(0, 0); DMA_V(0, 0); DMA_K(1, KSLOT);
    bf16x8 qr[NKS]; float cqv = 0.f;
    { const int prow = 64 + q0 + wid * QBLK + r32; const bf16_t* Qrow = Qb + (hb + prow) * (FOX ? 64 : 96);
      if (FOX) {
#pragma unroll
          for (int d0 = 0; d0 < 4; ++d0) qr[d0] = *(const bf16x8*)(Qrow + d0 * 16 + hi * 8);
          const short one = hi ? (short)0 : (short)0x3f80; qr[NKS - 1] = (bf16x8){one, one, one, 0, 0, 0, 0, 0};
          cqv = aux[hb + prow] * LOG2E;
      } else { const int row = b * T + q0 + wid * QBLK + r32; const float rq = C2M / sqrtf((aux[(size_t)row * 16 + 2 * h] + aux[(size_t)row * 16 + 2 * h + 1]) * (1.f / 96.f) + EPS);
#pragma unroll
          for (int d0 = 0; d0 < NKS; ++d0) { const bf16x8 raw = *(const bf16x8*)(Qrow + d0 * 16 + hi * 8); u32x4 w;
#pragma unroll
              for (int j = 0; j < 4; ++j) w[j] = cvtpk_s(bf2f((bf16_t)raw[2 * j]) * rq, bf2f((bf16_t)raw[2 * j + 1]) * rq);
              qr[d0] = __builtin_bit_cast(bf16x8, w); } } }
    float mhat = 0.f, l_reg = 0.f; f32x16 o[2]; o[0] = f32x16{}; o[1] = f32x16{}; f32x16 negm;
#pragma unroll
    for (int r = 0; r < 16; ++r) negm[r] = cqv;
    asm volatile("" : "+v"(negm));
    const int qrel = wid * QBLK + r32;
#define CMASK(P0, P1, t) do { int jb_ = (t) - (NT - 4); if (jb_ >= 0) cmask(P0, P1, jb_, qrel, hi); } while (0)
    bool resc = false; const bool bounded = m0 < 40.f;
#define RESC() do { if (resc) { asm volatile("s_waitcnt lgkmcnt(0)" ::: "memory"); \
        _Pragma("unroll") for (int d_ = 0; d_ < 2; ++d_) _Pragma("unroll") for (int r = 0; r < 16; ++r) o[d_][r] *= wsf[crow(r, hi)]; } } while (0)
    f32x16 pA0, pA1, pB0, pB1;
    int ks_prev = 3 * KSLOT, ks_cur = 0, ks_next = KSLOT, vs_prev = 2 * VSLOT, vs_cur = 0, vs_next = VSLOT;
#define ROT() do { ks_prev = ks_cur; ks_cur = ks_next; ks_next = (ks_next == (NKSLOT - 1) * KSLOT) ? 0 : ks_next + KSLOT; vs_prev = vs_cur; vs_cur = vs_next; vs_next = (vs_next == (NVSLOT - 1) * VSLOT) ? 0 : vs_next + VSLOT; } while (0)
    DMA_K(2, 2 * KSLOT);
    WAIT_BAR(2);
    { const lds_cptr kb = kp0;
#pragma unroll
      for (int d0 = 0; d0 < NKS; ++d0) { const bf16x8 b0 = LDSV8(kb + d0 * 2048), b1 = LDSV8(kb + d0 * 2048 + 512);
          if (d0 == 0) { pB0 = MFMA32(b0, qr[0], negm); pB1 = MFMA32(b1, qr[0], negm); } else { pB0 = MFMA32(b0, qr[d0], pB0); pB1 = MFMA32(b1, qr[d0], pB1); } }
      if (tb == 0) {
#pragma unroll
          for (int r = 0; r < 16; ++r) pB0[r] = -INFINITY;
#pragma unroll
          for (int r = 0; r < 8; ++r) pB1[r] = -INFINITY; }
      const float rm = bounded ? m0 : rowmax(pB0, pB1); mhat = rm;
#pragma unroll
      for (int r = 0; r < 16; ++r) { pB0[r] = __builtin_amdgcn_exp2f(pB0[r] - rm); pB1[r] = __builtin_amdgcn_exp2f(pB1[r] - rm); }
#pragma unroll
      for (int r = 0; r < 16; ++r) negm[r] = cqv - mhat;
      asm volatile("" : "+v"(negm)); }
    WAIT_BAR(0);
    DMA_K(3, ks_prev); DMA_V(1, vs_next);
    ROT();
    kload2(kf, kp0 + ks_cur, 0); kload2(kf, kp0 + ks_cur, 1);
    s16x4 vlo[8], vhi[8]; u32x4 pw0, pw1, pw2, pw3;
#define PKW(P, B) cvtpk_s(P[B], P[B + 1])
#define PAF(k) __builtin_bit_cast(bf16x8, pw##k)
#define VFR(i) (bf16x8){vlo[i][0], vlo[i][1], vlo[i][2], vlo[i][3], vhi[i][0], vhi[i][1], vhi[i][2], vhi[i][3]}
#define PIN(x) asm volatile("" : "+v"(x))
#define GAPA(MF, A0, A1, A2, A3, W0, W1, PW) do { MF; sacc += A0; sacc += A1; sacc += A2; sacc += A3; PIN(sacc); W0; W1; PIN(PW); SBAR(); } while (0)
#define EX(v) __builtin_amdgcn_exp2f(v)
#define GAPB(MF, X, B) do { MF; X[B] = EX(X[B]); X[B + 1] = EX(X[B + 1]); X[B + 2] = EX(X[B + 2]); X[B + 3] = EX(X[B + 3]); PIN(X); SBAR(); } while (0)
#define VRD(i) do { vlo[i] = vtr(vp_ + (((i) >> 2) * 4096 + ((i) & 3) * 1024)); vhi[i] = vtr(vp_ + (((i) >> 2) * 4096 + ((i) & 3) * 1024 + 512)); } while (0)
#define KRD(G, j) do { if (G) { kload2(kf, kp0 + ks_next, j); SBAR(); } } while (0)
#define KLD(f) do { kf[f] = LDSV8(kx_ + ((f) >> 1) * 2048 + ((f) & 1) * 512); } while (0)
#define STEP(C0, C1, P0, P1, t, GK, GV, GL) do { SBAR(); \
    const lds_cptr vp_ = vp0 + vs_prev; const lds_cptr kx_ = kp0 + ks_cur; \
    VRD(0); KLD(4); SBAR(); float sacc = (P0[0] + P0[1]); \
    GAPA(C0 = MFMA32(kf[0], qr[0], negm), P0[2], P0[3], P0[4], P0[5],     pw0[0] = PKW(P0, 0), pw0[1] = PKW(P0, 2), pw0); \
    VRD(4); KLD(5); SBAR(); GAPA(C1 = MFMA32(kf[1], qr[0], negm), P0[6], P0[7], P0[8], P0[9],     pw0[2] = PKW(P0, 4), pw0[3] = PKW(P0, 6), pw0); \
    VRD(1); KLD(6); SBAR(); GAPA(C0 = MFMA32(kf[2], qr[1], C0),   P0[10], P0[11], P0[12], P0[13], pw1[0] = PKW(P0, 8), pw1[1] = PKW(P0, 10), pw1); \
    VRD(5); KLD(7); SBAR(); GAPA(C1 = MFMA32(kf[3], qr[1], C1),   P0[14], P0[15], P1[0], P1[1],   pw1[2] = PKW(P0, 12), pw1[3] = PKW(P0, 14), pw1); \
    VRD(2); KLD(8); SBAR(); GAPA(C0 = MFMA32(kf[4], qr[2], C0),   P1[2], P1[3], P1[4], P1[5],     pw2[0] = PKW(P1, 0), pw2[1] = PKW(P1, 2), pw2); \
    VRD(6); KLD(9); SBAR(); GAPA(C1 = MFMA32(kf[5], qr[2], C1),   P1[6], P1[7], P1[8], P1[9],     pw2[2] = PKW(P1, 4), pw2[3] = PKW(P1, 6), pw2); \
    VRD(3); if (NKS == 6) KLD(10); SBAR(); GAPA(C0 = MFMA32(kf[6], qr[3], C0),   P1[10], P1[11], P1[12], P1[13], pw3[0] = PKW(P1, 8), pw3[1] = PKW(P1, 10), pw3); \
    VRD(7); if (NKS == 6) KLD(11); SBAR(); GAPA(C1 = MFMA32(kf[7], qr[3], C1),   P1[14], P1[15], 0.f, 0.f,       pw3[2] = PKW(P1, 12), pw3[3] = PKW(P1, 14), pw3); \
    C0 = MFMA32(kf[8], qr[4], C0); C1 = MFMA32(kf[9], qr[4], C1); if (NKS == 6) { C0 = MFMA32(kf[10], qr[NKS - 1], C0); C1 = MFMA32(kf[11], qr[NKS - 1], C1); } \
    l_reg += sacc; \
    if (GK) { DMA_K((t) + 3, ks_prev); } if (GV) { DMA_V((t) + 1, vs_next); } \
    CMASK(C0, C1, t); \
    resc = false; \
    if (!bounded) { float a = MX3(C0[0], C0[1], C1[0]), b_ = MX3(C0[2], C0[3], C1[1]); a = MX3(a, C1[2], C1[3]); \
      _Pragma("unroll") for (int r = 4; r < 16; r += 4) { a = MX3(a, C0[r], C0[r + 1]); b_ = MX3(b_, C0[r + 2], C0[r + 3]); a = MX3(a, C1[r], C1[r + 1]); b_ = MX3(b_, C1[r + 2], C1[r + 3]); } \
      float rm = __builtin_fmaxf(a, b_); { auto rr = __builtin_amdgcn_permlane32_swap(__float_as_uint(rm), __float_as_uint(rm), false, false); rm = __builtin_fmaxf(__uint_as_float(rr[0]), __uint_as_float(rr[1])); } \
      if (__builtin_expect(__any(rm > (float)THRL), 0)) { const float dl = __builtin_fmaxf(rm, 0.f); mhat += dl; \
        _Pragma("unroll") for (int r = 0; r < 16; ++r) { C0[r] -= dl; C1[r] -= dl; } \
        _Pragma("unroll") for (int r = 0; r < 16; ++r) negm[r] = cqv - mhat; asm volatile("" : "+v"(negm)); \
        const float f = __builtin_amdgcn_exp2f(-dl); l_reg *= f; if (hi == 0) wsf[r32] = f; resc = true; } } \
    SBAR(); \
    GAPB(o[0] = MFMA32(PAF(0), VFR(0), o[0]), C0, 0); \
    GAPB(o[1] = MFMA32(PAF(0), VFR(4), o[1]), C0, 4); \
    KRD(GL, 0); GAPB(o[0] = MFMA32(PAF(1), VFR(1), o[0]), C0, 8); \
    KRD(GL, 1); GAPB(o[1] = MFMA32(PAF(1), VFR(5), o[1]), C0, 12); \
    GAPB(o[0] = MFMA32(PAF(2), VFR(2), o[0]), C1, 0); \
    GAPB(o[1] = MFMA32(PAF(2), VFR(6), o[1]), C1, 4); \
    GAPB(o[0] = MFMA32(PAF(3), VFR(3), o[0]), C1, 8); \
    GAPB(o[1] = MFMA32(PAF(3), VFR(7), o[1]), C1, 12); \
    } while (0)
#define ENDW(tt) do { if ((tt) + 3 < NT) { WAIT_BAR(3); } else if ((tt) + 2 < NT) { WAIT_BAR(1); } else { WAIT_BAR(0); } } while (0)
    WAIT_BAR(3);
    STEP(pA0, pA1, pB0, pB1, 1, true, true, true); ENDW(1); RESC(); ROT();
    int t = 2;
#undef CMASK
#define CMASK(P0, P1, t) do { } while (0)
    for (; t + 5 < NT; t += 2) {
        STEP(pB0, pB1, pA0, pA1, t, true, true, true);     WAIT_BAR(3); RESC(); ROT();
        STEP(pA0, pA1, pB0, pB1, t + 1, true, true, true); WAIT_BAR(3); RESC(); ROT();
    }
#undef CMASK
#define CMASK(P0, P1, t) do { int jb_ = (t) - (NT - 4); if (jb_ >= 0) cmask(P0, P1, jb_, qrel, hi); } while (0)
    for (; t + 1 < NT; t += 2) {
        STEP(pB0, pB1, pA0, pA1, t, (t + 3 < NT), (t + 1 < NT), (t + 1 < NT));         ENDW(t);     RESC(); ROT();
        STEP(pA0, pA1, pB0, pB1, t + 1, (t + 4 < NT), (t + 2 < NT), (t + 2 < NT));     ENDW(t + 1); RESC(); ROT();
    }
    STEP(pB0, pB1, pA0, pA1, NT - 1, false, false, false); RESC();
    { float sacc = pB0[0] + pB0[1];
#pragma unroll
      for (int r = 2; r < 16; ++r) sacc += pB0[r];
#pragma unroll
      for (int r = 0; r < 16; ++r) sacc += pB1[r];
      l_reg += sacc;
      pw0 = (u32x4){PKW(pB0, 0), PKW(pB0, 2), PKW(pB0, 4), PKW(pB0, 6)}; pw1 = (u32x4){PKW(pB0, 8), PKW(pB0, 10), PKW(pB0, 12), PKW(pB0, 14)};
      pw2 = (u32x4){PKW(pB1, 0), PKW(pB1, 2), PKW(pB1, 4), PKW(pB1, 6)}; pw3 = (u32x4){PKW(pB1, 8), PKW(pB1, 10), PKW(pB1, 12), PKW(pB1, 14)};
      SBAR(); pv(o, vb0 + vs_cur, PAF(0), PAF(1), PAF(2), PAF(3)); }
#undef PKW
#undef PAF
#undef VFR
#undef PIN
#undef GAPA
#undef GAPB
#undef EX
#undef VRD
#undef KRD
#undef STEP
#undef KLD
#undef ENDW
    { auto rr = __builtin_amdgcn_permlane32_swap(__float_as_uint(l_reg), __float_as_uint(l_reg), false, false); l_reg = __uint_as_float(rr[0]) + __uint_as_float(rr[1]); }
    if (hi == 0) wsf[32 + r32] = l_reg; asm volatile("s_waitcnt lgkmcnt(0)" ::: "memory");
    float rli[16];
#pragma unroll
    for (int r = 0; r < 16; ++r) rli[r] = __builtin_amdgcn_rcpf(wsf[32 + crow(r, hi)]);
    bf16_t* Ow = O + (size_t)(b * T + q0 + wid * QBLK) * D + ocol;
    { bf16_t* stg = (bf16_t*)(shm + LDS_OST) + wid * 2048;
#pragma unroll
      for (int r = 0; r < 16; ++r) { const int orow = crow(r, hi);
#pragma unroll
          for (int d0 = 0; d0 < 2; ++d0) stg[orow * 64 + d0 * 32 + r32] = (bf16_t)f2bf(o[d0][r] * rli[r]); }
      asm volatile("s_waitcnt lgkmcnt(0)" ::: "memory");
#pragma unroll
      for (int i = 0; i < 4; ++i) { const int row = i * 8 + (lane >> 3), ch = lane & 7; const u32x4 v = *(const u32x4*)(stg + row * 64 + ch * 8); ATTN_STORE16(Ow + (size_t)row * D + ch * 8, v); } }
    asm volatile("s_waitcnt lgkmcnt(0)\n\ts_barrier" ::: "memory");
    __builtin_amdgcn_s_setprio(0);
#undef DMA_K
#undef DMA_V
#undef CMASK
#undef RESC
#undef ROT
}
#undef SBAR
#undef WAIT_BAR
#undef MFMA32
#undef MX3
#undef LDSV8
}
constexpr int CW_QATT = 13312, CW_QCONV = CW_QATT + 64 * 8;
__device__ __forceinline__ int wg_dequeue(unsigned* head, volatile __attribute__((address_space(3))) unsigned* slot) {
    __syncthreads();
    if (threadIdx.x == 0) *slot = __hip_atomic_fetch_add(head, 1u, __ATOMIC_RELAXED, __HIP_MEMORY_SCOPE_AGENT);
    __syncthreads();
    return (int)*slot;
}
__device__ __forceinline__ void attn_phase(const Ctx& C, char* shm, unsigned* ctl, unsigned xcc, volatile __attribute__((address_space(3))) unsigned* slot) {
    float m0_mla, m0_fox;
    { const int l = threadIdx.x & 63; float a = fmaxf(fabsf(C.g_q_mla[l]), l < 32 ? fabsf(C.g_q_mla[64 + l]) : 0.f), b2 = fmaxf(fabsf(C.g_k_mla[l]), l < 32 ? fabsf(C.g_k_mla[64 + l]) : 0.f), c = fabsf(C.g_q_fox[l]), d = fabsf(C.g_k_fox[l]);
#pragma unroll
      for (int o = 1; o < 64; o <<= 1) { a = fmaxf(a, __shfl_xor(a, o)); b2 = fmaxf(b2, __shfl_xor(b2, o)); c = fmaxf(c, __shfl_xor(c, o)); d = fmaxf(d, __shfl_xor(d, o)); }
      m0_mla = 9.797958971f * a * b2 * LOG2E * 1.02f; m0_fox = 8.0f * c * d * LOG2E * 1.02f; }
    const float prune = -(2.0f * m0_fox + 40.0f);
    unsigned pre = 128u;
    if (threadIdx.x == 0) pre = __hip_atomic_fetch_add(ctl + CW_QATT + 64 * (int)(xcc & 7u), 1u, __ATOMIC_RELAXED, __HIP_MEMORY_SCOPE_AGENT);
    for (bool own = true;;) {
        __syncthreads();
        if (threadIdx.x == 0) { int grp = (int)(xcc & 7u); unsigned tk = 128u;
            if (own) tk = pre;
            if (tk >= 128u) { unsigned hd[8];
#pragma unroll
                for (int g = 0; g < 8; ++g) hd[g] = __hip_atomic_load(ctl + CW_QATT + 64 * g, __ATOMIC_RELAXED, __HIP_MEMORY_SCOPE_AGENT);
                int pick = -1;
#pragma unroll
                for (int g = 7; g >= 0; --g) { const int gg = (int)((xcc + 1u + (unsigned)g) & 7u); unsigned hv = 0u;
#pragma unroll
                    for (int q = 0; q < 8; ++q) hv = (q == gg) ? hd[q] : hv;
                    if (hv < 128u) pick = gg; }
                if (pick >= 0) { grp = pick; tk = __hip_atomic_fetch_add(ctl + CW_QATT + 64 * grp, 1u, __ATOMIC_RELAXED, __HIP_MEMORY_SCOPE_AGENT); } else tk = 0xffffu; }
            *slot = (tk << 8) | (unsigned)grp; }
        __syncthreads();
        const unsigned sv = *slot; const int grp = (int)(sv & 7u), i = (int)(sv >> 8);
        if (i >= 0xffff) break;
        if (i >= 128) { own = false; continue; }
        if (grp != (int)(xcc & 7u)) own = false;
        if (own && threadIdx.x == 0) pre = __hip_atomic_fetch_add(ctl + CW_QATT + 64 * grp, 1u, __ATOMIC_RELAXED, __HIP_MEMORY_SCOPE_AGENT);
        {
            const int fox = i >> 6, j = i & 63, st = 4 * grp + 2 * (j & 1) + fox, qb = 31 - (j >> 1), bh = st >> 1, b = bh >> 3, h = bh & 7;
            if (!fox) att::attn_unit<6, false, 8>(b, h, qb, C.QM, C.KM, C.VM, C.main.SSQQ, C.O, h * 64, shm, m0_mla, 0);
            else { const int lane = threadIdx.x & 63, cand = 2 * lane; const size_t hb = (size_t)bh * PR;
                bool ok = cand <= 4 * qb;
                if (ok && cand > 0) ok = (C.CUM[hb + 64 + 256 * qb] - C.CUM[hb + 64 * cand - 1]) * LOG2E < prune;
                const unsigned long long m = __ballot(ok); const int tb = 2 * (63 - __builtin_clzll(m));
                att::attn_unit<5, true, 8>(b, h, qb, C.FQ, C.FK, C.FV, C.CUM, C.O, 512 + h * 64, shm, m0_fox, __builtin_amdgcn_readfirstlane(tb)); } } }
    constexpr int NCHUNK = (2 * I_GU + I_DN + 7) / 8;
    for (;;) { const int c = wg_dequeue(ctl + CW_QCONV, slot); if (c >= NCHUNK) break;
        const int w_ = __builtin_amdgcn_readfirstlane(threadIdx.x >> 6); p0_late<1>(C, (float*)shm + w_ * TSCR, c * 8 + w_, NCHUNK * 8, threadIdx.x & 63); }
}
#define LAS __attribute__((address_space(3)))
constexpr int CW_BAR = 1024;
constexpr size_t CTL_ZERO_BYTES = 65536;
constexpr int LDSCTL_OFF = 131072, MISC_OFF = LDSCTL_OFF + 320;
#define XB_TMO      128
#define XB_XCNT(j)  (256  + 64 * (j))
#define XB_XSUB(j)  (1280 + 64 * (j))
#define XB_XGEN(j)  (2304 + 64 * (j))
#define XB_TOP      3328
#define XB_TOPGEN   3392
#define XCD_BAR_WORDS 3456
#define XB_SPIN_CAP (1u << 18)

__device__ __forceinline__ unsigned xb_ld(unsigned* p)              { return __hip_atomic_load(p, __ATOMIC_RELAXED, __HIP_MEMORY_SCOPE_AGENT); }
__device__ __forceinline__ unsigned xb_add(unsigned* p, unsigned v) { return __hip_atomic_fetch_add(p, v, __ATOMIC_RELAXED, __HIP_MEMORY_SCOPE_AGENT); }
__device__ __forceinline__ unsigned xb_xcc_id() { return (unsigned)__builtin_amdgcn_s_getreg((3 << 11) | 20) & 0xFu; }
#define XB_SPIN(cond, bar) do { unsigned _sp = 0; while (cond) { __builtin_amdgcn_s_sleep(1); \
    if ((++_sp & 255u) == 0u) { if (xb_ld(&(bar)[XB_TMO])) break; if (_sp > XB_SPIN_CAP) { atomicAdd(&(bar)[XB_TMO], 1u); break; } } } } while (0)

constexpr int CW_SIDE = 12288;
__device__ __forceinline__ void side_wait(unsigned* w, unsigned target, unsigned* bar) {
    if (threadIdx.x == 0) { XB_SPIN(xb_ld(w) < target, bar); __builtin_amdgcn_fence(__ATOMIC_ACQUIRE, "agent"); asm volatile("s_waitcnt vmcnt(0)" ::: "memory"); }
    __syncthreads();
}
struct XcdBarrier {
    unsigned* bar; unsigned x;
    volatile LAS unsigned* st;
};

__device__ __forceinline__ XcdBarrier xcd_barrier_post(unsigned* bar, volatile LAS unsigned* st) {
    XcdBarrier b; b.bar = bar; b.x = xb_xcc_id(); b.st = st;
    if (threadIdx.x == 0) (void)xb_add(&bar[XB_XCNT(b.x)], 1u);
    return b;
}
__device__ __forceinline__ void xcd_barrier_complete(unsigned* bar, unsigned x, unsigned& nloc, unsigned& nx) {
    const unsigned G = gridDim.x * gridDim.y * gridDim.z;
    unsigned sum, cnt, mine, sp = 0u;
    for (;;) {
        sum = 0u; cnt = 0u; mine = 0u;
#pragma unroll
        for (unsigned j = 0; j < 16; ++j) { const unsigned c = xb_ld(&bar[XB_XCNT(j)]); sum += c; cnt += (c > 0u) ? 1u : 0u; mine = (j == x) ? c : mine; }
        if (sum == G) break;
        __builtin_amdgcn_s_sleep(1);
        if ((++sp & 255u) == 0u) { if (xb_ld(&bar[XB_TMO])) break; if (sp > XB_SPIN_CAP) { atomicAdd(&bar[XB_TMO], 1u); break; } }
    }
    nloc = mine > 0u ? mine : 1u; nx = cnt > 0u ? cnt : 1u;
}

__device__ __forceinline__ void xcd_barrier(const XcdBarrier& b) {
    asm volatile("s_waitcnt vmcnt(0)" ::: "memory");
    __syncthreads();
    if (threadIdx.x == 0) {
        unsigned* bar = b.bar;
        __builtin_amdgcn_s_waitcnt(0);
        unsigned nloc = b.st[0], nx = b.st[1];
        if (nloc == 0u) { xcd_barrier_complete(bar, b.x, nloc, nx); b.st[0] = nloc; b.st[1] = nx; }
        const unsigned old = xb_add(&bar[XB_XSUB(b.x)], 1u);
        const unsigned gen = old / nloc;
        if (old + 1u == (gen + 1u) * nloc) {
            __builtin_amdgcn_fence(__ATOMIC_RELEASE, "agent");
            asm volatile("s_waitcnt vmcnt(0)" ::: "memory");
            const unsigned og = xb_add(&bar[XB_TOP], 1u);
            const unsigned tg = og / nx;
            if (og + 1u == (tg + 1u) * nx) xb_add(&bar[XB_TOPGEN], 1u);
            else XB_SPIN(xb_ld(&bar[XB_TOPGEN]) == tg, bar);
            __builtin_amdgcn_fence(__ATOMIC_ACQUIRE, "agent");
            xb_add(&bar[XB_XGEN(b.x)], 1u);
            asm volatile("s_waitcnt vmcnt(0)" ::: "memory");
        } else {
            XB_SPIN(xb_ld(&bar[XB_XGEN(b.x)]) == gen, bar);
            __builtin_amdgcn_fence(__ATOMIC_ACQUIRE, "agent");
            asm volatile("s_waitcnt vmcnt(0)" ::: "memory");
        }
    }
    __syncthreads();
}

constexpr int NWAVES = 8, LDS_BYTES = 147456;
__device__ __forceinline__ void fk_aug(const Ctx& C, int b, int h, int p, float cum) {
    C.CUM[arow(b, h, p)] = cum;
    const float cc = -cum * LOG2E; const unsigned hi = f2bf(cc); const float r1 = cc - __uint_as_float(hi << 16); const unsigned mid = f2bf(r1); const float r2 = r1 - __uint_as_float(mid << 16); const unsigned lo = f2bf(r2);
    *(u32x4*)(C.FK + kaddr(b, h, p, 64, DFK)) = (u32x4){hi | (mid << 16), lo, 0u, 0u}; *(u32x4*)(C.FK + kaddr(b, h, p, 72, DFK)) = (u32x4){0u, 0u, 0u, 0u};
}
__device__ __forceinline__ void scan_block(const Ctx& C, int bh, float* lds_f, int tid) {
    const int b = bh >> 3, h = bh & 7, lane = tid & 63, w = tid >> 6; constexpr int PER = 16;
    float v[PER]; const int e0 = tid * PER;
#pragma unroll
    for (int i = 0; i < PER; ++i) v[i] = C.main.LOGF[(size_t)(b * T + e0 + i) * 8 + h];
#pragma unroll
    for (int i = 1; i < PER; ++i) v[i] += v[i - 1];
    float s = v[PER - 1];
#pragma unroll
    for (int o = 1; o < 64; o <<= 1) { const float n = __shfl_up(s, o); if (lane >= o) s += n; }
    if (lane == 63) lds_f[w] = s;
    __syncthreads();
    float off = s - v[PER - 1];
#pragma unroll
    for (int j = 0; j < 8; ++j) if (j < w) off += lds_f[j];
#pragma unroll
    for (int i = 0; i < PER; ++i) fk_aug(C, b, h, 64 + e0 + i, off + v[i]);
    if (tid < 16) { float c = 0.f; for (int r = tid + 1; r < 16; ++r) c += C.mt.LOGF[r * 8 + h]; fk_aug(C, b, h, 48 + tid, -c); }
    if (tid >= 256) { const int r = (tid >> 3) & 15, ch = tid & 7;
        if (tid < 384) *(u32x4*)(C.FK + kaddr(b, h, 48 + r, 8 * ch, DFK)) = *(const u32x4*)(C.MFK + (r * 8 + h) * 64 + 8 * ch);
        else *(u32x4*)(C.FV + vaddr(b, h, 48 + r, 8 * ch)) = *(const u32x4*)(C.MFV + (r * 8 + h) * 64 + 8 * ch); }
    if (tid < 48) { const int p = tid; C.CUM[arow(b, h, p)] = 0.f;
        const u32x4 z = {0u, 0u, 0u, 0u};
        for (int j = 0; j < DFK / 8; ++j) *(u32x4*)(C.FK + kaddr(b, h, p, 8 * j, DFK)) = z;
        for (int j = 0; j < DQM / 8; ++j) *(u32x4*)(C.KM + kaddr(b, h, p, 8 * j, DQM)) = z;
        for (int j = 0; j < 8; ++j) { *(u32x4*)(C.FV + vaddr(b, h, p, 8 * j)) = z; *(u32x4*)(C.VM + vaddr(b, h, p, 8 * j)) = z; } }
    __syncthreads();
}
#define GEMM_PHASE(g, E) do { int t_ = threadIdx.x; asm volatile("" : "+v"(t_)); pg8::StaticOrder S_; S_.init((g).M, (g).N, G, (int)blockIdx.x); \
    pg8::gemm_phase<std::remove_cv_t<std::remove_reference_t<decltype(E)>>, pg8::StaticOrder, true, true>(ldsp, g, S_, E, t_); } while (0)
__global__ void __launch_bounds__(NWAVES * 64, 2) mega_fwd(KArgs a) {
    extern __shared__ __attribute__((aligned(16))) unsigned char lds[];
    const Ctx C = make_ctx(a);
    PG8_LAS unsigned char* ldsp = (PG8_LAS unsigned char*)lds;
    const int tid = threadIdx.x, lane = tid & 63, wave = __builtin_amdgcn_readfirstlane(tid >> 6);
    const int G = gridDim.x, gw = blockIdx.x * NWAVES + wave, NGW = G * NWAVES;
    for (int u = tid; u < (LDS_BYTES - LDSCTL_OFF) / 4; u += NWAVES * 64) ((LAS unsigned*)((LAS unsigned char*)lds + LDSCTL_OFF))[u] = 0u;
    __syncthreads();
    PG8_LAS float* const gtab = (PG8_LAS float*)(ldsp + LDSCTL_OFF + 8192);
    if (tid < 320) gtab[tid] = tid < 64 ? C.g_q_fox[tid] : tid < 128 ? C.g_k_fox[tid - 64] : tid < 224 ? C.g_q_mla[tid - 128] : C.g_k_mla[tid - 224];
    __syncthreads();
    unsigned* const ctl = (unsigned*)(a.ws + WS_CTL);
    const XcdBarrier bar = xcd_barrier_post(ctl + CW_BAR, (volatile LAS unsigned*)((LAS unsigned char*)lds + MISC_OFF) + 8);
    p0_prologue(C, (float*)lds + wave * TSCR, gw, wave * G + (int)blockIdx.x, NGW, lane);
    xcd_barrier(bar);
    { const int s_ = (int)blockIdx.x - G / 2, NS = G - G / 2; unsigned* const side = ctl + CW_SIDE;
      const bool dn = s_ >= NS - 16, wn = s_ >= 48 && s_ < 66;
      if (s_ >= 0) {
          for (int t = s_; t < FF / 16; t += NS) { task_gateup(C.mt.XN1, C.W1GU, nullptr, C.mt.HB, t, lane, wave, (float*)lds); __syncthreads(); }
          if (wave == 0) { asm volatile("s_waitcnt vmcnt(0)" ::: "memory"); if (tid == 0) xb_add(side, 1u); } }
      const pg8::Gemm g{C.main.XN1, C.W1GU, M, 2 * FF, D, D}; const pg8::EpiSwiglu E{C.main.HB, nullptr};
      const int cut = dn ? 1 : wn ? 2 : 1 << 20; int nseg = 2; asm volatile("" : "+s"(nseg));
      for (int seg = 0; seg < nseg; ++seg) {
          { int t_ = threadIdx.x; asm volatile("" : "+v"(t_)); pg8::StaticOrder S_; S_.init(g.M, g.N, G, (int)blockIdx.x); S_.off = seg ? cut : 0; S_.cnt = seg ? 1 << 20 : cut;
            pg8::gemm_phase<pg8::EpiSwiglu, pg8::StaticOrder, true, true>(ldsp, g, S_, E, t_); }
          if (seg == 0 && dn) { side_wait(side, NS, ctl + CW_BAR);
              task_down(C.mt.HB, FF, C.W1D, C.mt.base1, C.mt.H, 0.5f, C.mt.XN, C.mt.SSQ1, s_ - (NS - 16), lane, wave, (float*)lds);
              if (wave == 0) { asm volatile("s_waitcnt vmcnt(0)" ::: "memory"); if (tid == 0) xb_add(side + 64, 1u); }
              __syncthreads(); }
          if (seg == 0 && wn) { side_wait(side + 64, 16, ctl + CW_BAR); task_win(C, C.mt, 0, s_ - 48, lane, wave, (float*)lds); __syncthreads(); } }
      if (s_ >= 0 && !dn && !wn) p0_late<0>(C, (float*)lds + wave * TSCR, (s_ < 48 ? s_ : s_ - 18) * NWAVES + wave, (NS - 34) * NWAVES, lane); }
    xcd_barrier(bar);
    { const pg8::Gemm g{C.main.HB, C.W1D, M, D, FF, FF}; const pg8::EpiResid<1, 0> E{C.main.base1, nullptr, C.main.XN, C.main.SSQ1}; GEMM_PHASE(g, E); }
    xcd_barrier(bar);
    { const pg8::Gemm g{C.main.XN, C.WIN, M, 2048, D, D}; PG8_LAS float* rst = (PG8_LAS float*)(ldsp + LDSCTL_OFF + 1024);
      { pg8::StaticOrder S_; S_.init(g.M, g.N, G, (int)blockIdx.x); pg8::rs_table_fill(C.main.SSQ1, S_, rst, tid); }
      const pg8::EpiWin E{C, rst, gtab}; GEMM_PHASE(g, E); }
    xcd_barrier(bar);
    { int k_ = 128; asm volatile("" : "+s"(k_)); const pg8::Gemm g{C.main.CKV, C.WUKV, M, 1024, k_, k_}; const pg8::EpiUkv E{gtab + 224, C.main.SSQCKV, C.main.SSQKPE, C.main.KPE, C.KM, C.VM, C.ROPE}; GEMM_PHASE(g, E); }
    { const int sb = (int)blockIdx.x - (G - 24);
      if (sb >= 0 && sb < 16) scan_block(C, sb, (float*)lds, tid);
      if (sb >= 16) { task_uqkv(C, C.mt, 8 + (sb - 16), lane, wave, (float*)lds); __syncthreads(); } }
    { int k_ = 256; asm volatile("" : "+s"(k_)); const pg8::Gemm g{C.main.CQ, C.WUQ, M, 768, k_, k_}; const pg8::EpiUq E{gtab + 128, C.main.SSQCQ, C.main.SSQQ, C.QM, C.ROPE}; GEMM_PHASE(g, E); }
    xcd_barrier(bar);
    { static_assert(MISC_OFF + 64 <= LDS_BYTES && att::LDS_BYTES <= LDSCTL_OFF, "attention LDS");
      attn_phase(C, (char*)lds, ctl, bar.x, (volatile LAS unsigned*)((LAS unsigned char*)lds + MISC_OFF) + 12); }
    xcd_barrier(bar);
    { const pg8::Gemm g{C.O, C.WOUT, M, D, D, D}; const pg8::EpiResid<0, 1> E{C.main.XN, nullptr, C.main.XN, C.SSQ2}; GEMM_PHASE(g, E); }
    xcd_barrier(bar);
    { const pg8::Gemm g{C.main.XN, C.W2GU, M, 2 * FF, D, D}; PG8_LAS float* rst = (PG8_LAS float*)(ldsp + LDSCTL_OFF + 1024);
      { pg8::StaticOrder S_; S_.init(g.M, g.N, G, (int)blockIdx.x); pg8::rs_table_fill(C.SSQ2, S_, rst, tid); }
      const pg8::EpiSwiglu E{C.main.HB, rst}; GEMM_PHASE(g, E); }
    xcd_barrier(bar);
    { const pg8::Gemm g{C.main.HB, C.W2D, M, D, FF, FF}; const pg8::EpiResid<1, 1> E{C.main.XN, C.out, nullptr, nullptr}; GEMM_PHASE(g, E); }
}

extern "C" void kernel_launch(void* const* d_in, const int* in_sizes, int n_in, void* d_out, int out_size, void* d_ws, size_t ws_size, hipStream_t stream) {
    static int grid = 0;
    if (grid == 0) {
        if (n_in != 22 || in_sizes[0] != M * D || out_size != M * D || ws_size < WS_END) { fprintf(stderr, "kernel_launch: unexpected shapes (n_in %d, in0 %d, out %d, ws %zu)\n", n_in, n_in > 0 ? in_sizes[0] : -1, out_size, ws_size); grid = -1; return; }
        int dev = 0, cus = 0, per_cu = 0;
        if (hipGetDevice(&dev) != hipSuccess || hipDeviceGetAttribute(&cus, hipDeviceAttributeMultiprocessorCount, dev) != hipSuccess) { grid = -1; return; }
        if (hipFuncSetAttribute((const void*)mega_fwd, hipFuncAttributeMaxDynamicSharedMemorySize, LDS_BYTES) != hipSuccess) { fprintf(stderr, "kernel_launch: hipFuncSetAttribute failed\n"); grid = -1; return; }
        if (hipOccupancyMaxActiveBlocksPerMultiprocessor(&per_cu, (const void*)mega_fwd, NWAVES * 64, LDS_BYTES) != hipSuccess || per_cu < 1) { fprintf(stderr, "kernel_launch: occupancy query reports %d blocks per CU\n", per_cu); grid = -1; return; }
        grid = cus;
    }
    if (grid < 0) return;
    if (hipMemsetAsync((char*)d_ws + WS_CTL, 0, CTL_ZERO_BYTES, stream) != hipSuccess) { fprintf(stderr, "kernel_launch: hipMemsetAsync of the control words failed\n"); return; }
    KArgs a{}; for (int i = 0; i < 22; ++i) a.in[i] = (const float*)d_in[i]; a.out = (float*)d_out; a.ws = (unsigned char*)d_ws;
    void* args[] = {&a};
    const hipError_t e = hipLaunchCooperativeKernel((const void*)mega_fwd, dim3(grid), dim3(NWAVES * 64), args, LDS_BYTES, stream);
    if (e != hipSuccess) fprintf(stderr, "kernel_launch: cooperative launch failed: %s (grid %d)\n", hipGetErrorString(e), grid);
}
```

Measured before the change: 937.1 us.

## Add XCD-local barriers, fused MLA epilogues, and cost-ordered attention scheduling

Several independent changes land together. Blocks are remapped to a per-XCD id so the FFN and projection GEMM phases can use XCD-local barriers instead of device-wide ones. New fused UKV/UQ epilogues stage norm and rope data in LDS. The forgetting-attention first-tile bounds are precomputed during the scan and used to sort the attention queue by estimated cost. The next-ticket prefetch moves inside the attention unit, and some waitcnts are relaxed. The intent is to cut global sync stalls and load imbalance, at the cost of more complexity and possible ordering or correctness risk under the local barriers.

```diff
diff --git a/kernel.hip b/kernel.hip
--- a/kernel.hip
+++ b/kernel.hip
@@ -32,7 +32,7 @@
 static_assert(WS_QM + (size_t)NB * 8 * PR * DQM * 2 <= WS_KM && WS_KM + (size_t)NB * 8 * PR * DQM * 2 <= WS_VM && WS_VM + (size_t)NB * 8 * PR * 64 * 2 <= WS_O && WS_O + (size_t)M * D * 2 <= WS_END, "ws map 2");
 static_assert(WS_ROPE + (size_t)NPOS * 16 * 8 <= WS_META && WS_CUM + (size_t)NB * 8 * PR * 4 <= WS_SSQ1 && WS_HB + (size_t)M * FF * 2 <= WS_END, "ws map 3");
 constexpr size_t MO_XNM = 0, MO_HB = 32 * KiB, MO_H = 128 * KiB, MO_XN = 192 * KiB, MO_SSQ1 = 224 * KiB, MO_CQ = 228 * KiB, MO_SSQCQ = 236 * KiB, MO_CKV = 237 * KiB, MO_SSQCKV = 241 * KiB,
-                 MO_KPE = 242 * KiB, MO_SSQKPE = 244 * KiB, MO_LOGF = 245 * KiB, MO_SSQQ = 246 * KiB, MO_FKS = 256 * KiB, MO_FVS = 272 * KiB;
+                 MO_KPE = 242 * KiB, MO_SSQKPE = 244 * KiB, MO_LOGF = 245 * KiB, MO_SSQQ = 246 * KiB, MO_FKS = 256 * KiB, MO_FVS = 272 * KiB, MO_FOXTB = 288 * KiB;
 
 __device__ __forceinline__ float bf2f(bf16_t v) { return __uint_as_float((unsigned)v << 16); }
 __device__ __forceinline__ unsigned f2bf(float f) { unsigned u = __float_as_uint(f); return (u + 0x7fffu + ((u >> 16) & 1u)) >> 16; }
@@ -75,7 +75,7 @@
     const float *x, *meta, *g_ffn1, *w1g, *w1u, *w1d, *g_mix, *w_in, *g_cq, *w_uq, *g_ckv, *w_ukv, *g_q_mla, *g_k_mla, *b_forget, *g_q_fox, *g_k_fox, *w_out, *g_ffn2, *w2g, *w2u, *w2d;
     float* out; unsigned char* ws;
     bf16_t *W1GU, *W1D, *W2GU, *W2D, *WIN, *WOUT, *WUQ, *WUKV; float* ROPE;
-    bf16_t *FQ, *FK, *FV, *QM, *KM, *VM, *O; float* CUM; float* SSQ2; bf16_t *MFK, *MFV;
+    bf16_t *FQ, *FK, *FV, *QM, *KM, *VM, *O; float* CUM; float* SSQ2; bf16_t *MFK, *MFV; int* FOXTB;
     RowSet main, mt;
 };
 __device__ __forceinline__ Ctx make_ctx(const KArgs& a) {
@@ -93,7 +93,7 @@
     unsigned char* mw = ws + WS_META; RowSet& t = c.mt; t.nrows = NMETA; t.meta = 1; t.XN1 = (bf16_t*)(mw + MO_XNM); t.base1 = c.meta; t.HB = (bf16_t*)(mw + MO_HB); t.H = (float*)(mw + MO_H); t.XN = (bf16_t*)(mw + MO_XN);
     t.SSQ1 = (float*)(mw + MO_SSQ1); t.CQ = (bf16_t*)(mw + MO_CQ); t.SSQCQ = (float*)(mw + MO_SSQCQ); t.CKV = (bf16_t*)(mw + MO_CKV); t.SSQCKV = (float*)(mw + MO_SSQCKV); t.KPE = (float*)(mw + MO_KPE);
     t.SSQKPE = (float*)(mw + MO_SSQKPE); t.LOGF = (float*)(mw + MO_LOGF); t.SSQQ = (float*)(mw + MO_SSQQ);
-    c.MFK = (bf16_t*)(mw + MO_FKS); c.MFV = (bf16_t*)(mw + MO_FVS);
+    c.MFK = (bf16_t*)(mw + MO_FKS); c.MFV = (bf16_t*)(mw + MO_FVS); c.FOXTB = (int*)(mw + MO_FOXTB);
     return c;
 }
 __device__ __forceinline__ size_t arow(int b, int h, int p) { return (size_t)((b * 8 + h) * PR + p); }
@@ -117,13 +117,13 @@
     for (int j = 0; j < 8; ++j) { const int k = k0 + 8 * j + 2 * kr; float ge = 1.f, go = 1.f; if (gain) { ge = gain[k]; go = gain[k + 1]; }
         u32x4 p; p.x = pk2(e[j].x * ge, o[j].x * go); p.y = pk2(e[j].y * ge, o[j].y * go); p.z = pk2(e[j].z * ge, o[j].z * go); p.w = pk2(e[j].w * ge, o[j].w * go);
         *(u32x4*)(scr + (4 * j + kr) * 68 + 4 * x) = p; }
-    asm volatile("s_waitcnt vmcnt(0) lgkmcnt(0)" ::: "memory");
+    asm volatile("s_waitcnt lgkmcnt(0)" ::: "memory");
     const int c = lane >> 3;
 #pragma unroll
     for (int j = 0; j < 8; ++j) { const int n = (lane & 7) + 8 * j; if (n0 + n < N) { const unsigned* t = scr + (4 * c) * 68 + n;
         const u32x4 v = {t[0], t[68], t[136], t[204]};
         *(u32x4*)(WT + (size_t)map(n0 + n) * K + k0 + 8 * c) = v; } }
-    asm volatile("s_waitcnt vmcnt(0) lgkmcnt(0)" ::: "memory");
+    asm volatile("s_waitcnt lgkmcnt(0)" ::: "memory");
 }
 struct MapId { __device__ int operator()(int n) const { return n; } };
 struct MapGate { __device__ int operator()(int n) const { return gu_row_gate(n); } };
@@ -501,7 +501,8 @@
     PG8_WAIT_V(0);
     if constexpr (!ALIGN_EPI) { if (wr == 0) PG8_BAR; }
     PG8_BAR;
-    if constexpr (Epi::AFTER_DRAIN) { E.fused(acc, cur, wr, wc, fr, fq, lds, wid, lane); S.done(cur); }
+    if constexpr (Epi::AFTER_DRAIN) { E.fused(acc, cur, wr, wc, fr, fq, lds, wid, lane); S.done(cur);
+        PG8_WAIT_L(0); PG8_BAR; }
 #undef PG8_SA
 #undef PG8_SB
 #undef PG8_STAGE
@@ -696,6 +697,90 @@
                 } else {
 #pragma unroll
                     for (int bj = 0; bj < 2; ++bj) *(u32x4*)(VM + vaddr(b, h, p, 32 * bj + 8 * fq)) = pack8(acc[ai][bj][m][0] * rs, acc[ai][bj][m][1] * rs); }
+                if (m & 1) asm volatile("" ::: "memory"); }
+    }
+};
+}
+
+namespace pg8 {
+constexpr int FS_ROWF = 36;
+__device__ __forceinline__ void fused_stage(PG8_LAS unsigned char* lds, const float* ssq4, float inv_n, const float* ssqkpe, const float* kpe, const float* rope, int row0, bool want_rope, int wid, int lane) {
+    PG8_LAS float* RS = (PG8_LAS float*)lds; PG8_LAS float* SK = RS + 256; PG8_LAS float* KP = RS + 512; PG8_LAS float* RP = KP + 256 * FS_ROWF;
+    const int tid = wid * 64 + lane, r = tid >> 1, hf = tid & 1, row = row0 + r, p = 64 + (row & (T - 1));
+    f32x4 a[4], c[4]; f32x4 q4 = {0.f, 0.f, 0.f, 0.f}; float sk = 0.f;
+#pragma unroll
+    for (int i = 0; i < 4; ++i) { a[i] = (f32x4){0.f, 0.f, 0.f, 0.f}; c[i] = a[i]; }
+    if (want_rope) {
+#pragma unroll
+        for (int i = 0; i < 4; ++i) { c[i] = *(const f32x4*)(rope + (size_t)(p - 48) * 32 + 16 * hf + 4 * i); if (kpe) a[i] = *(const f32x4*)(kpe + (size_t)row * 32 + 16 * hf + 4 * i); } }
+    if (hf == 0) { q4 = *(const f32x4*)(ssq4 + (size_t)row * 4); if (ssqkpe) sk = ssqkpe[row]; }
+    if (want_rope) {
+#pragma unroll
+        for (int i = 0; i < 4; ++i) { *(PG8_LAS f32x4*)(RP + r * FS_ROWF + 16 * hf + 4 * i) = c[i]; if (kpe) *(PG8_LAS f32x4*)(KP + r * FS_ROWF + 16 * hf + 4 * i) = a[i]; } }
+    if (hf == 0) { RS[r] = __builtin_amdgcn_rsqf(((q4[0] + q4[1]) + (q4[2] + q4[3])) * inv_n + EPS); SK[r] = sk; }
+    asm volatile("s_waitcnt vmcnt(0) lgkmcnt(0)" ::: "memory"); __builtin_amdgcn_s_barrier(); asm volatile("" ::: "memory");
+}
+struct EpiUkvF {
+    static constexpr bool PERM = true, AFTER_DRAIN = true, HAS_INIT = false;
+    const PG8_LAS float* g_k_mla; const float* SSQCKV; const float* SSQKPE; const float* KPE; bf16_t* KM; bf16_t* VM; const float* ROPE;
+    __device__ __forceinline__ void fused(const f32x4 (&acc)[2][2][4][2], const Unit& u, int wr, int wc, int fr, int fq, PG8_LAS unsigned char* lds, int wid, int lane) const {
+        const int pn = u.pn, h = (pn & 1) * 4 + wc;
+        fused_stage(lds, SSQCKV, 1.f / 128.f, SSQKPE, KPE, ROPE, u.pm * BM, pn < 2, wid, lane);
+        const PG8_LAS float* RS = (const PG8_LAS float*)lds; const PG8_LAS float* SK = RS + 256; const PG8_LAS float* KP = RS + 512; const PG8_LAS float* RP = KP + 256 * FS_ROWF;
+#pragma unroll
+        for (int ai = 0; ai < 2; ++ai)
+#pragma unroll
+            for (int m = 0; m < 4; ++m) { const int rr = ai * HALF + wr * 64 + m * 16 + fr, row = u.pm * BM + rr; const float rs = RS[rr];
+                const int b = row >> 13, p = 64 + (row & (T - 1));
+                if (pn < 2) { float sq = 0.f;
+#pragma unroll
+                    for (int bj = 0; bj < 2; ++bj)
+#pragma unroll
+                        for (int n = 0; n < 2; ++n) { const f32x4 v = acc[ai][bj][m][n] * rs; sq += (v[0] * v[0] + v[1] * v[1]) + (v[2] * v[2] + v[3] * v[3]); }
+                    const float rk = __builtin_amdgcn_rsqf((fq_sum(sq) + SK[rr]) * (1.f / 96.f) + EPS); const float rrk = rs * rk;
+#pragma unroll
+                    for (int bj = 0; bj < 2; ++bj) { const f32x4 g0 = *(const PG8_LAS f32x4*)(g_k_mla + 32 * bj + 8 * fq), g1 = *(const PG8_LAS f32x4*)(g_k_mla + 32 * bj + 8 * fq + 4);
+                        *(u32x4*)(KM + kaddr(b, h, p, 32 * bj + 8 * fq, DQM)) = pack8(acc[ai][bj][m][0] * g0 * rrk, acc[ai][bj][m][1] * g1 * rrk); }
+                    const f32x4 t0 = *(const PG8_LAS f32x4*)(RP + rr * FS_ROWF + 8 * fq), t1 = *(const PG8_LAS f32x4*)(RP + rr * FS_ROWF + 8 * fq + 4);
+                    const f32x4 cs = {t0[0], t0[2], t1[0], t1[2]}, sn = {t0[1], t0[3], t1[1], t1[3]};
+                    const f32x4 y1 = *(const PG8_LAS f32x4*)(KP + rr * FS_ROWF + 4 * fq) * *(const PG8_LAS f32x4*)(g_k_mla + 64 + 4 * fq) * rk, y2 = *(const PG8_LAS f32x4*)(KP + rr * FS_ROWF + 16 + 4 * fq) * *(const PG8_LAS f32x4*)(g_k_mla + 80 + 4 * fq) * rk;
+                    const f32x4 o1 = y1 * cs - y2 * sn, o2 = y2 * cs + y1 * sn; u32x2 w1, w2; w1.x = cvt_pk_bf16(o1[0], o1[1]); w1.y = cvt_pk_bf16(o1[2], o1[3]); w2.x = cvt_pk_bf16(o2[0], o2[1]); w2.y = cvt_pk_bf16(o2[2], o2[3]);
+                    *(u32x2*)(KM + kaddr(b, h, p, 64 + 4 * fq, DQM)) = w1; *(u32x2*)(KM + kaddr(b, h, p, 80 + 4 * fq, DQM)) = w2;
+                } else {
+#pragma unroll
+                    for (int bj = 0; bj < 2; ++bj) *(u32x4*)(VM + vaddr(b, h, p, 32 * bj + 8 * fq)) = pack8(acc[ai][bj][m][0] * rs, acc[ai][bj][m][1] * rs); }
+                if (m & 1) asm volatile("" ::: "memory"); }
+    }
+};
+struct EpiUqF {
+    static constexpr bool PERM = true, AFTER_DRAIN = true, HAS_INIT = false;
+    const PG8_LAS float* g_q_mla; const float* SSQCQ; float* SSQQ; bf16_t* QM; const float* ROPE;
+    __device__ __forceinline__ void fused(const f32x4 (&acc)[2][2][4][2], const Unit& u, int wr, int wc, int fr, int fq, PG8_LAS unsigned char* lds, int wid, int lane) const {
+        const int pn = u.pn;
+        fused_stage(lds, SSQCQ, 1.f / 256.f, nullptr, nullptr, ROPE, u.pm * BM, pn == 2, wid, lane);
+        const PG8_LAS float* RS = (const PG8_LAS float*)lds; const PG8_LAS float* RP = RS + 512 + 256 * FS_ROWF;
+#pragma unroll
+        for (int ai = 0; ai < 2; ++ai)
+#pragma unroll
+            for (int m = 0; m < 4; ++m) { const int rr = ai * HALF + wr * 64 + m * 16 + fr, row = u.pm * BM + rr; const float rs = RS[rr];
+                const int b = row >> 13, p = 64 + (row & (T - 1));
+                if (pn < 2) { const int h = pn * 4 + wc; bf16_t* dst = QM + arow(b, h, p) * DQM; float sq = 0.f;
+#pragma unroll
+                    for (int bj = 0; bj < 2; ++bj) { const f32x4 v0 = acc[ai][bj][m][0] * rs, v1 = acc[ai][bj][m][1] * rs;
+                        sq += (v0[0] * v0[0] + v0[1] * v0[1]) + (v0[2] * v0[2] + v0[3] * v0[3]) + (v1[0] * v1[0] + v1[1] * v1[1]) + (v1[2] * v1[2] + v1[3] * v1[3]);
+                        const f32x4 g0 = *(const PG8_LAS f32x4*)(g_q_mla + 32 * bj + 8 * fq), g1 = *(const PG8_LAS f32x4*)(g_q_mla + 32 * bj + 8 * fq + 4);
+                        *(u32x4*)(dst + 32 * bj + 8 * fq) = pack8(v0 * g0, v1 * g1); }
+                    sq = fq_sum(sq); if (fq == 0) SSQQ[(size_t)row * 16 + 2 * h] = sq;
+                } else { const f32x4 t0 = *(const PG8_LAS f32x4*)(RP + rr * FS_ROWF + 8 * fq), t1 = *(const PG8_LAS f32x4*)(RP + rr * FS_ROWF + 8 * fq + 4);
+                    const f32x4 cs = {t0[0], t0[2], t1[0], t1[2]}, sn = {t0[1], t0[3], t1[1], t1[3]};
+                    const f32x4 g0 = *(const PG8_LAS f32x4*)(g_q_mla + 64 + 4 * fq), g1 = *(const PG8_LAS f32x4*)(g_q_mla + 80 + 4 * fq);
+#pragma unroll
+                    for (int bj = 0; bj < 2; ++bj) { const int h = 2 * wc + bj; const f32x4 v0 = acc[ai][bj][m][0] * rs, v1 = acc[ai][bj][m][1] * rs;
+                        float sq = (v0[0] * v0[0] + v0[1] * v0[1]) + (v0[2] * v0[2] + v0[3] * v0[3]) + (v1[0] * v1[0] + v1[1] * v1[1]) + (v1[2] * v1[2] + v1[3] * v1[3]);
+                        sq = fq_sum(sq); if (fq == 0) SSQQ[(size_t)row * 16 + 2 * h + 1] = sq;
+                        const f32x4 y1 = v0 * g0, y2 = v1 * g1; const f32x4 o1 = y1 * cs - y2 * sn, o2 = y2 * cs + y1 * sn;
+                        bf16_t* dst = QM + arow(b, h, p) * DQM; u32x2 w1, w2; w1.x = cvt_pk_bf16(o1[0], o1[1]); w1.y = cvt_pk_bf16(o1[2], o1[3]); w2.x = cvt_pk_bf16(o2[0], o2[1]); w2.y = cvt_pk_bf16(o2[2], o2[3]);
+                        *(u32x2*)(dst + 64 + 4 * fq) = w1; *(u32x2*)(dst + 80 + 4 * fq) = w2; } }
                 if (m & 1) asm volatile("" ::: "memory"); }
     }
 };
@@ -753,7 +838,7 @@
 #endif
 #define MFMA32(a, b, c) __builtin_amdgcn_mfma_f32_32x32x16_bf16(a, b, c, 0, 0, 0)
 template <int NKS, bool FOX, int THRL>
-__device__ __forceinline__ void attn_unit(int b, int h, int qb, const bf16_t* Qb, const bf16_t* __restrict__ Kb, const bf16_t* __restrict__ Vb, const float* aux, bf16_t* O, int ocol, char* shm, float m0, int tb) {
+__device__ __forceinline__ void attn_unit(int b, int h, int qb, const bf16_t* Qb, const bf16_t* __restrict__ Kb, const bf16_t* __restrict__ Vb, const float* aux, bf16_t* O, int ocol, char* shm, float m0, int tb, unsigned* qhead, unsigned& pre) {
     constexpr int DK = NKS * 16, NX = NKS * 2 - 8;
     int tid = threadIdx.x; asm volatile("" : "+v"(tid));
     const int lane = tid & 63, r32 = lane & 31, hi = lane >> 5; const int wid = __builtin_amdgcn_readfirstlane(tid >> 6);
@@ -874,6 +959,7 @@
         STEP(pB0, pB1, pA0, pA1, t, true, true, true);     WAIT_BAR(3); RESC(); ROT();
         STEP(pA0, pA1, pB0, pB1, t + 1, true, true, true); WAIT_BAR(3); RESC(); ROT();
     }
+    if (qhead != nullptr && threadIdx.x == 0) pre = __hip_atomic_fetch_add(qhead, 1u, __ATOMIC_RELAXED, __HIP_MEMORY_SCOPE_AGENT);
 #undef CMASK
 #define CMASK(P0, P1, t) do { int jb_ = (t) - (NT - 4); if (jb_ >= 0) cmask(P0, P1, jb_, qrel, hi); } while (0)
     for (; t + 1 < NT; t += 2) {
@@ -930,6 +1016,18 @@
 #undef MX3
 #undef LDSV8
 }
+__device__ __forceinline__ float fox_bound(const Ctx& C) {
+    const int l = threadIdx.x & 63; float c = fabsf(C.g_q_fox[l]), d = fabsf(C.g_k_fox[l]);
+#pragma unroll
+    for (int o = 1; o < 64; o <<= 1) { c = fmaxf(c, __shfl_xor(c, o)); d = fmaxf(d, __shfl_xor(d, o)); }
+    return 8.0f * c * d * LOG2E * 1.02f;
+}
+__device__ __forceinline__ int fox_first_tile(const Ctx& C, int bh, int qb, float prune) {
+    const int lane = threadIdx.x & 63, cand = 2 * lane; const size_t hb = (size_t)bh * PR;
+    bool ok = cand <= 4 * qb;
+    if (ok && cand > 0) ok = (C.CUM[hb + 64 + 256 * qb] - C.CUM[hb + 64 * cand - 1]) * LOG2E < prune;
+    const unsigned long long m = __ballot(ok); return __builtin_amdgcn_readfirstlane(2 * (63 - __builtin_clzll(m)));
+}
 constexpr int CW_QATT = 13312, CW_QCONV = CW_QATT + 64 * 8;
 __device__ __forceinline__ int wg_dequeue(unsigned* head, volatile __attribute__((address_space(3))) unsigned* slot) {
     __syncthreads();
@@ -943,7 +1041,15 @@
 #pragma unroll
       for (int o = 1; o < 64; o <<= 1) { a = fmaxf(a, __shfl_xor(a, o)); b2 = fmaxf(b2, __shfl_xor(b2, o)); c = fmaxf(c, __shfl_xor(c, o)); d = fmaxf(d, __shfl_xor(d, o)); }
       m0_mla = 9.797958971f * a * b2 * LOG2E * 1.02f; m0_fox = 8.0f * c * d * LOG2E * 1.02f; }
-    const float prune = -(2.0f * m0_fox + 40.0f);
+    unsigned short* const qkey = (unsigned short*)(shm + 122880); unsigned char* const qord = (unsigned char*)(shm + 122880 + 2048);
+    static_assert(att::LDS_BYTES <= 122880 && 122880 + 2048 + 1024 <= 131072, "order tables");
+    for (int e = threadIdx.x; e < 1024; e += 512) { const int g = e >> 7, i = e & 127, fox = i >> 6, j = i & 63, st = 4 * g + 2 * (j & 1) + fox, qb = 31 - (j >> 1);
+        qkey[e] = (unsigned short)(fox ? 9 * (4 * qb + 5 - C.FOXTB[(st >> 1) * 32 + qb]) : 10 * (4 * qb + 5)); }
+    __syncthreads();
+    for (int e = threadIdx.x; e < 1024; e += 512) { const int g = e >> 7, i = e & 127; const unsigned mine = qkey[e]; int r = 0;
+        for (int k = 0; k < 128; ++k) { const unsigned o = qkey[g * 128 + k]; r += (o > mine || (o == mine && k < i)) ? 1 : 0; }
+        qord[g * 128 + r] = (unsigned char)i; }
+    __syncthreads();
     unsigned pre = 128u;
     if (threadIdx.x == 0) pre = __hip_atomic_fetch_add(ctl + CW_QATT + 64 * (int)(xcc & 7u), 1u, __ATOMIC_RELAXED, __HIP_MEMORY_SCOPE_AGENT);
     for (bool own = true;;) {
@@ -962,19 +1068,16 @@
                 if (pick >= 0) { grp = pick; tk = __hip_atomic_fetch_add(ctl + CW_QATT + 64 * grp, 1u, __ATOMIC_RELAXED, __HIP_MEMORY_SCOPE_AGENT); } else tk = 0xffffu; }
             *slot = (tk << 8) | (unsigned)grp; }
         __syncthreads();
-        const unsigned sv = *slot; const int grp = (int)(sv & 7u), i = (int)(sv >> 8);
+        const unsigned sv = *slot; const int grp = (int)(sv & 7u); int i = (int)(sv >> 8);
         if (i >= 0xffff) break;
         if (i >= 128) { own = false; continue; }
         if (grp != (int)(xcc & 7u)) own = false;
-        if (own && threadIdx.x == 0) pre = __hip_atomic_fetch_add(ctl + CW_QATT + 64 * grp, 1u, __ATOMIC_RELAXED, __HIP_MEMORY_SCOPE_AGENT);
+        unsigned* const qhead = own ? ctl + CW_QATT + 64 * grp : nullptr;
         {
+            i = qord[grp * 128 + i];
             const int fox = i >> 6, j = i & 63, st = 4 * grp + 2 * (j & 1) + fox, qb = 31 - (j >> 1), bh = st >> 1, b = bh >> 3, h = bh & 7;
-            if (!fox) att::attn_unit<6, false, 8>(b, h, qb, C.QM, C.KM, C.VM, C.main.SSQQ, C.O, h * 64, shm, m0_mla, 0);
-            else { const int lane = threadIdx.x & 63, cand = 2 * lane; const size_t hb = (size_t)bh * PR;
-                bool ok = cand <= 4 * qb;
-                if (ok && cand > 0) ok = (C.CUM[hb + 64 + 256 * qb] - C.CUM[hb + 64 * cand - 1]) * LOG2E < prune;
-                const unsigned long long m = __ballot(ok); const int tb = 2 * (63 - __builtin_clzll(m));
-                att::attn_unit<5, true, 8>(b, h, qb, C.FQ, C.FK, C.FV, C.CUM, C.O, 512 + h * 64, shm, m0_fox, __builtin_amdgcn_readfirstlane(tb)); } } }
+            if (!fox) att::attn_unit<6, false, 8>(b, h, qb, C.QM, C.KM, C.VM, C.main.SSQQ, C.O, h * 64, shm, m0_mla, 0, qhead, pre);
+            else att::attn_unit<5, true, 8>(b, h, qb, C.FQ, C.FK, C.FV, C.CUM, C.O, 512 + h * 64, shm, m0_fox, __builtin_amdgcn_readfirstlane(C.FOXTB[bh * 32 + qb]), qhead, pre); } }
     constexpr int NCHUNK = (2 * I_GU + I_DN + 7) / 8;
     for (;;) { const int c = wg_dequeue(ctl + CW_QCONV, slot); if (c >= NCHUNK) break;
         const int w_ = __builtin_amdgcn_readfirstlane(threadIdx.x >> 6); p0_late<1>(C, (float*)shm + w_ * TSCR, c * 8 + w_, NCHUNK * 8, threadIdx.x & 63); }
@@ -1010,21 +1113,21 @@
 
 __device__ __forceinline__ XcdBarrier xcd_barrier_post(unsigned* bar, volatile LAS unsigned* st) {
     XcdBarrier b; b.bar = bar; b.x = xb_xcc_id(); b.st = st;
-    if (threadIdx.x == 0) (void)xb_add(&bar[XB_XCNT(b.x)], 1u);
+    if (threadIdx.x == 0) st[2] = xb_add(&bar[XB_XCNT(b.x)], 1u);
     return b;
 }
-__device__ __forceinline__ void xcd_barrier_complete(unsigned* bar, unsigned x, unsigned& nloc, unsigned& nx) {
+__device__ __forceinline__ void xcd_barrier_complete(unsigned* bar, unsigned x, unsigned& nloc, unsigned& nx, unsigned& even) {
     const unsigned G = gridDim.x * gridDim.y * gridDim.z;
-    unsigned sum, cnt, mine, sp = 0u;
+    unsigned sum, cnt, mine, mx, hi, sp = 0u;
     for (;;) {
-        sum = 0u; cnt = 0u; mine = 0u;
-#pragma unroll
-        for (unsigned j = 0; j < 16; ++j) { const unsigned c = xb_ld(&bar[XB_XCNT(j)]); sum += c; cnt += (c > 0u) ? 1u : 0u; mine = (j == x) ? c : mine; }
+        sum = 0u; cnt = 0u; mine = 0u; mx = 0u; hi = 0u;
+#pragma unroll
+        for (unsigned j = 0; j < 16; ++j) { const unsigned c = xb_ld(&bar[XB_XCNT(j)]); sum += c; cnt += (c > 0u) ? 1u : 0u; mine = (j == x) ? c : mine; mx = c > mx ? c : mx; hi += (j >= 8u) ? c : 0u; }
         if (sum == G) break;
         __builtin_amdgcn_s_sleep(1);
         if ((++sp & 255u) == 0u) { if (xb_ld(&bar[XB_TMO])) break; if (sp > XB_SPIN_CAP) { atomicAdd(&bar[XB_TMO], 1u); break; } }
     }
-    nloc = mine > 0u ? mine : 1u; nx = cnt > 0u ? cnt : 1u;
+    nloc = mine > 0u ? mine : 1u; nx = cnt > 0u ? cnt : 1u; even = (sum == G && cnt == 8u && mx * 8u == G && hi == 0u) ? 1u : 0u;
 }
 
 __device__ __forceinline__ void xcd_barrier(const XcdBarrier& b) {
@@ -1034,7 +1137,7 @@
         unsigned* bar = b.bar;
         __builtin_amdgcn_s_waitcnt(0);
         unsigned nloc = b.st[0], nx = b.st[1];
-        if (nloc == 0u) { xcd_barrier_complete(bar, b.x, nloc, nx); b.st[0] = nloc; b.st[1] = nx; }
+        if (nloc == 0u) { unsigned even; xcd_barrier_complete(bar, b.x, nloc, nx, even); b.st[0] = nloc; b.st[1] = nx; b.st[3] = even; }
         const unsigned old = xb_add(&bar[XB_XSUB(b.x)], 1u);
         const unsigned gen = old / nloc;
         if (old + 1u == (gen + 1u) * nloc) {
@@ -1056,6 +1159,18 @@
     __syncthreads();
 }
 
+__device__ __forceinline__ void xcc_local_barrier(const XcdBarrier& b) {
+    asm volatile("s_waitcnt vmcnt(0)" ::: "memory");
+    __syncthreads();
+    if (threadIdx.x == 0) {
+        unsigned* bar = b.bar; const unsigned nloc = b.st[0];
+        const unsigned old = xb_add(&bar[XB_XSUB(b.x)], 1u), gen = old / nloc;
+        if (old + 1u == (gen + 1u) * nloc) xb_add(&bar[XB_XGEN(b.x)], 1u); else XB_SPIN(xb_ld(&bar[XB_XGEN(b.x)]) == gen, bar);
+        __builtin_amdgcn_fence(__ATOMIC_ACQUIRE, "agent");
+        asm volatile("s_waitcnt vmcnt(0)" ::: "memory");
+    }
+    __syncthreads();
+}
 constexpr int NWAVES = 8, LDS_BYTES = 147456;
 __device__ __forceinline__ void fk_aug(const Ctx& C, int b, int h, int p, float cum) {
     C.CUM[arow(b, h, p)] = cum;
@@ -1065,8 +1180,12 @@
 __device__ __forceinline__ void scan_block(const Ctx& C, int bh, float* lds_f, int tid) {
     const int b = bh >> 3, h = bh & 7, lane = tid & 63, w = tid >> 6; constexpr int PER = 16;
     float v[PER]; const int e0 = tid * PER;
-#pragma unroll
-    for (int i = 0; i < PER; ++i) v[i] = C.main.LOGF[(size_t)(b * T + e0 + i) * 8 + h];
+    float* const cl = lds_f + 1024;
+#pragma unroll
+    for (int k = 0; k < PER; ++k) cl[tid + 512 * k] = C.main.LOGF[(size_t)(b * T + tid + 512 * k) * 8 + h];
+    __syncthreads();
+#pragma unroll
+    for (int j = 0; j < PER / 4; ++j) { const f32x4 q = *(const f32x4*)(cl + e0 + 4 * j); v[4 * j] = q[0]; v[4 * j + 1] = q[1]; v[4 * j + 2] = q[2]; v[4 * j + 3] = q[3]; }
 #pragma unroll
     for (int i = 1; i < PER; ++i) v[i] += v[i - 1];
     float s = v[PER - 1];
@@ -1078,7 +1197,10 @@
 #pragma unroll
     for (int j = 0; j < 8; ++j) if (j < w) off += lds_f[j];
 #pragma unroll
-    for (int i = 0; i < PER; ++i) fk_aug(C, b, h, 64 + e0 + i, off + v[i]);
+    for (int j = 0; j < PER / 4; ++j) *(f32x4*)(cl + e0 + 4 * j) = (f32x4){off + v[4 * j], off + v[4 * j + 1], off + v[4 * j + 2], off + v[4 * j + 3]};
+    __syncthreads();
+#pragma unroll
+    for (int k = 0; k < PER; ++k) fk_aug(C, b, h, 64 + tid + 512 * k, cl[tid + 512 * k]);
     if (tid < 16) { float c = 0.f; for (int r = tid + 1; r < 16; ++r) c += C.mt.LOGF[r * 8 + h]; fk_aug(C, b, h, 48 + tid, -c); }
     if (tid >= 256) { const int r = (tid >> 3) & 15, ch = tid & 7;
         if (tid < 384) *(u32x4*)(C.FK + kaddr(b, h, 48 + r, 8 * ch, DFK)) = *(const u32x4*)(C.MFK + (r * 8 + h) * 64 + 8 * ch);
@@ -1089,8 +1211,15 @@
         for (int j = 0; j < DQM / 8; ++j) *(u32x4*)(C.KM + kaddr(b, h, p, 8 * j, DQM)) = z;
         for (int j = 0; j < 8; ++j) { *(u32x4*)(C.FV + vaddr(b, h, p, 8 * j)) = z; *(u32x4*)(C.VM + vaddr(b, h, p, 8 * j)) = z; } }
     __syncthreads();
-}
-#define GEMM_PHASE(g, E) do { int t_ = threadIdx.x; asm volatile("" : "+v"(t_)); pg8::StaticOrder S_; S_.init((g).M, (g).N, G, (int)blockIdx.x); \
+    { const float prune = -(2.0f * fox_bound(C) + 40.0f);
+      for (int qb = w; qb < 32; qb += 8) {
+          const int cand = 2 * lane; bool ok = cand <= 4 * qb;
+          if (ok && cand > 0) ok = (cl[256 * qb] - cl[64 * cand - 65]) * LOG2E < prune;
+          const unsigned long long m = __ballot(ok); if (lane == 0) C.FOXTB[bh * 32 + qb] = 2 * (63 - __builtin_clzll(m)); } }
+    __syncthreads();
+}
+#define GEMM_PHASE(g, E) GEMM_PHASE_ID(g, E, (int)blockIdx.x)
+#define GEMM_PHASE_ID(g, E, id) do { int t_ = threadIdx.x; asm volatile("" : "+v"(t_)); pg8::StaticOrder S_; S_.init((g).M, (g).N, G, (id)); \
     pg8::gemm_phase<std::remove_cv_t<std::remove_reference_t<decltype(E)>>, pg8::StaticOrder, true, true>(ldsp, g, S_, E, t_); } while (0)
 __global__ void __launch_bounds__(NWAVES * 64, 2) mega_fwd(KArgs a) {
     extern __shared__ __attribute__((aligned(16))) unsigned char lds[];
@@ -1107,15 +1236,18 @@
     const XcdBarrier bar = xcd_barrier_post(ctl + CW_BAR, (volatile LAS unsigned*)((LAS unsigned char*)lds + MISC_OFF) + 8);
     p0_prologue(C, (float*)lds + wave * TSCR, gw, wave * G + (int)blockIdx.x, NGW, lane);
     xcd_barrier(bar);
-    { const int s_ = (int)blockIdx.x - G / 2, NS = G - G / 2; unsigned* const side = ctl + CW_SIDE;
+    volatile LAS unsigned* const bst = (volatile LAS unsigned*)((LAS unsigned char*)lds + MISC_OFF) + 8;
+    const bool byxcc = bst[3] != 0u && G == 256; const int pid = byxcc ? (int)(bst[2] * 8u + bar.x) : (int)blockIdx.x;
+    { const int s_ = pid - G / 2, NS = G - G / 2; unsigned* const side = ctl + CW_SIDE;
       const bool dn = s_ >= NS - 16, wn = s_ >= 48 && s_ < 66;
       if (s_ >= 0) {
-          for (int t = s_; t < FF / 16; t += NS) { task_gateup(C.mt.XN1, C.W1GU, nullptr, C.mt.HB, t, lane, wave, (float*)lds); __syncthreads(); }
+          if (!dn && !wn)
+              for (int t = s_ < 48 ? s_ : s_ - 18; t < FF / 16; t += NS - 34) { task_gateup(C.mt.XN1, C.W1GU, nullptr, C.mt.HB, t, lane, wave, (float*)lds); __syncthreads(); }
           if (wave == 0) { asm volatile("s_waitcnt vmcnt(0)" ::: "memory"); if (tid == 0) xb_add(side, 1u); } }
       const pg8::Gemm g{C.main.XN1, C.W1GU, M, 2 * FF, D, D}; const pg8::EpiSwiglu E{C.main.HB, nullptr};
       const int cut = dn ? 1 : wn ? 2 : 1 << 20; int nseg = 2; asm volatile("" : "+s"(nseg));
       for (int seg = 0; seg < nseg; ++seg) {
-          { int t_ = threadIdx.x; asm volatile("" : "+v"(t_)); pg8::StaticOrder S_; S_.init(g.M, g.N, G, (int)blockIdx.x); S_.off = seg ? cut : 0; S_.cnt = seg ? 1 << 20 : cut;
+          { int t_ = threadIdx.x; asm volatile("" : "+v"(t_)); pg8::StaticOrder S_; S_.init(g.M, g.N, G, pid); S_.off = seg ? cut : 0; S_.cnt = seg ? 1 << 20 : cut;
             pg8::gemm_phase<pg8::EpiSwiglu, pg8::StaticOrder, true, true>(ldsp, g, S_, E, t_); }
           if (seg == 0 && dn) { side_wait(side, NS, ctl + CW_BAR);
               task_down(C.mt.HB, FF, C.W1D, C.mt.base1, C.mt.H, 0.5f, C.mt.XN, C.mt.SSQ1, s_ - (NS - 16), lane, wave, (float*)lds);
@@ -1123,29 +1255,33 @@
               __syncthreads(); }
           if (seg == 0 && wn) { side_wait(side + 64, 16, ctl + CW_BAR); task_win(C, C.mt, 0, s_ - 48, lane, wave, (float*)lds); __syncthreads(); } }
       if (s_ >= 0 && !dn && !wn) p0_late<0>(C, (float*)lds + wave * TSCR, (s_ < 48 ? s_ : s_ - 18) * NWAVES + wave, (NS - 34) * NWAVES, lane); }
+    if (byxcc) xcc_local_barrier(bar); else xcd_barrier(bar);
+    { const pg8::Gemm g{C.main.HB, C.W1D, M, D, FF, FF}; const pg8::EpiResid<1, 0> E{C.main.base1, nullptr, C.main.XN, C.main.SSQ1}; GEMM_PHASE_ID(g, E, pid); }
+    if (byxcc) xcc_local_barrier(bar); else xcd_barrier(bar);
+    { const pg8::Gemm g{C.main.XN, C.WIN, M, 2048, D, D}; PG8_LAS float* rst = (PG8_LAS float*)(ldsp + LDSCTL_OFF + 1024);
+      { pg8::StaticOrder S_; S_.init(g.M, g.N, G, pid); pg8::rs_table_fill(C.main.SSQ1, S_, rst, tid); }
+      const pg8::EpiWin E{C, rst, gtab}; GEMM_PHASE_ID(g, E, pid); }
     xcd_barrier(bar);
-    { const pg8::Gemm g{C.main.HB, C.W1D, M, D, FF, FF}; const pg8::EpiResid<1, 0> E{C.main.base1, nullptr, C.main.XN, C.main.SSQ1}; GEMM_PHASE(g, E); }
-    xcd_barrier(bar);
-    { const pg8::Gemm g{C.main.XN, C.WIN, M, 2048, D, D}; PG8_LAS float* rst = (PG8_LAS float*)(ldsp + LDSCTL_OFF + 1024);
-      { pg8::StaticOrder S_; S_.init(g.M, g.N, G, (int)blockIdx.x); pg8::rs_table_fill(C.main.SSQ1, S_, rst, tid); }
-      const pg8::EpiWin E{C, rst, gtab}; GEMM_PHASE(g, E); }
-    xcd_barrier(bar);
-    { int k_ = 128; asm volatile("" : "+s"(k_)); const pg8::Gemm g{C.main.CKV, C.WUKV, M, 1024, k_, k_}; const pg8::EpiUkv E{gtab + 224, C.main.SSQCKV, C.main.SSQKPE, C.main.KPE, C.KM, C.VM, C.ROPE}; GEMM_PHASE(g, E); }
+    { int k_ = 128; asm volatile("" : "+s"(k_)); const pg8::Gemm g{C.main.CKV, C.WUKV, M, 1024, k_, k_};
+      if (G >= 256) { const pg8::EpiUkvF E{gtab + 224, C.main.SSQCKV, C.main.SSQKPE, C.main.KPE, C.KM, C.VM, C.ROPE}; GEMM_PHASE(g, E); }
+      else { const pg8::EpiUkv E{gtab + 224, C.main.SSQCKV, C.main.SSQKPE, C.main.KPE, C.KM, C.VM, C.ROPE}; GEMM_PHASE(g, E); } }
     { const int sb = (int)blockIdx.x - (G - 24);
       if (sb >= 0 && sb < 16) scan_block(C, sb, (float*)lds, tid);
       if (sb >= 16) { task_uqkv(C, C.mt, 8 + (sb - 16), lane, wave, (float*)lds); __syncthreads(); } }
-    { int k_ = 256; asm volatile("" : "+s"(k_)); const pg8::Gemm g{C.main.CQ, C.WUQ, M, 768, k_, k_}; const pg8::EpiUq E{gtab + 128, C.main.SSQCQ, C.main.SSQQ, C.QM, C.ROPE}; GEMM_PHASE(g, E); }
+    { int k_ = 256; asm volatile("" : "+s"(k_)); const pg8::Gemm g{C.main.CQ, C.WUQ, M, 768, k_, k_};
+      if (G >= 192) { const pg8::EpiUqF E{gtab + 128, C.main.SSQCQ, C.main.SSQQ, C.QM, C.ROPE}; GEMM_PHASE(g, E); }
+      else { const pg8::EpiUq E{gtab + 128, C.main.SSQCQ, C.main.SSQQ, C.QM, C.ROPE}; GEMM_PHASE(g, E); } }
     xcd_barrier(bar);
     { static_assert(MISC_OFF + 64 <= LDS_BYTES && att::LDS_BYTES <= LDSCTL_OFF, "attention LDS");
       attn_phase(C, (char*)lds, ctl, bar.x, (volatile LAS unsigned*)((LAS unsigned char*)lds + MISC_OFF) + 12); }
     xcd_barrier(bar);
-    { const pg8::Gemm g{C.O, C.WOUT, M, D, D, D}; const pg8::EpiResid<0, 1> E{C.main.XN, nullptr, C.main.XN, C.SSQ2}; GEMM_PHASE(g, E); }
-    xcd_barrier(bar);
+    { const pg8::Gemm g{C.O, C.WOUT, M, D, D, D}; const pg8::EpiResid<0, 1> E{C.main.XN, nullptr, C.main.XN, C.SSQ2}; GEMM_PHASE_ID(g, E, pid); }
+    if (byxcc) xcc_local_barrier(bar); else xcd_barrier(bar);
     { const pg8::Gemm g{C.main.XN, C.W2GU, M, 2 * FF, D, D}; PG8_LAS float* rst = (PG8_LAS float*)(ldsp + LDSCTL_OFF + 1024);
-      { pg8::StaticOrder S_; S_.init(g.M, g.N, G, (int)blockIdx.x); pg8::rs_table_fill(C.SSQ2, S_, rst, tid); }
-      const pg8::EpiSwiglu E{C.main.HB, rst}; GEMM_PHASE(g, E); }
-    xcd_barrier(bar);
-    { const pg8::Gemm g{C.main.HB, C.W2D, M, D, FF, FF}; const pg8::EpiResid<1, 1> E{C.main.XN, C.out, nullptr, nullptr}; GEMM_PHASE(g, E); }
+      { pg8::StaticOrder S_; S_.init(g.M, g.N, G, pid); pg8::rs_table_fill(C.SSQ2, S_, rst, tid); }
+      const pg8::EpiSwiglu E{C.main.HB, rst}; GEMM_PHASE_ID(g, E, pid); }
+    if (byxcc) xcc_local_barrier(bar); else xcd_barrier(bar);
+    { const pg8::Gemm g{C.main.HB, C.W2D, M, D, FF, FF}; const pg8::EpiResid<1, 1> E{C.main.XN, C.out, nullptr, nullptr}; GEMM_PHASE_ID(g, E, pid); }
 }
 
 extern "C" void kernel_launch(void* const* d_in, const int* in_sizes, int n_in, void* d_out, int out_size, void* d_ws, size_t ws_size, hipStream_t stream) {
```

Result: faster. 896.3 us, median of 3 (-4.4%).
